# Kernel optimization log

Measured on AMD Instinct MI355X. Metric: run time of the kernel, lower is better.

Reference implementation:

```python
"""Hybrid decoder trunk: DEPTH interleaved layers with sandwich RMSNorm.

Layer i uses token mixer (i mod 2): even layers use multi-scale retention in
chunkwise-recurrent form (RetNet), odd layers use causal differential attention
(Diff-Transformer) with a shared learned T5 relative-position bias. Every layer
is followed by a dense SwiGLU FFN. Each sub-layer is x <- x + RMSNorm_post(f(RMSNorm_pre(x))).

Inputs:  x (BATCH, SEQ, D_MODEL) float32 plus learned parameters.
Output:  (BATCH, SEQ, D_MODEL) float32.
"""
import math
import jax, jax.numpy as jnp
from jax import lax

D_MODEL = 1024
BATCH = 2
SEQ = 8192
DEPTH = 4

N_MIXERS = 2
N_RET_LAYERS = (DEPTH + 1) // 2
N_DIFF_LAYERS = DEPTH // 2
RMS_EPS = 1e-6

RET_HEADS = 4
RET_DK = D_MODEL // RET_HEADS
RET_DV = 2 * RET_DK
RET_CHUNK = 128
ROPE_BASE = 10000.0
RET_IN = 2 * RET_HEADS * RET_DK + 2 * RET_HEADS * RET_DV

DIFF_HEADS = 8
DIFF_DH = D_MODEL // (2 * DIFF_HEADS)
DIFF_DV = 2 * DIFF_DH
DIFF_IN = 4 * DIFF_HEADS * DIFF_DH + DIFF_HEADS * DIFF_DV
Q_BLOCK = 128
NEG_BIG = -1e30

REL_BUCKETS = 32
REL_MAX_EXACT = REL_BUCKETS // 2
REL_MAX_DIST = 128

D_FF = -(-8 * D_MODEL // (3 * 256)) * 256


def rmsnorm(x, g):
    xf = x.astype(jnp.float32)
    y = xf * lax.rsqrt(jnp.mean(xf * xf, axis=-1, keepdims=True) + RMS_EPS)
    return (y * g.astype(jnp.float32)).astype(x.dtype)


def rms_unit(xf):
    return xf * lax.rsqrt(jnp.mean(xf * xf, axis=-1, keepdims=True) + RMS_EPS)


def rotary(x, pos):
    half = x.shape[-1] // 2
    inv = ROPE_BASE ** (-jnp.arange(half, dtype=jnp.float32) / half)
    ang = pos[:, None] * inv[None, :]
    cos, sin = jnp.cos(ang), jnp.sin(ang)
    x1, x2 = x[..., :half], x[..., half:]
    return jnp.concatenate([x1 * cos - x2 * sin, x1 * sin + x2 * cos], axis=-1)


def retention_mixer(h, w_in, w_out):
    B, S, _ = h.shape
    H, C = RET_HEADS, RET_CHUNK
    n_chunks = S // C
    proj = h @ w_in
    q, k, v, gate = jnp.split(
        proj, [H * RET_DK, 2 * H * RET_DK, 2 * H * RET_DK + H * RET_DV], axis=-1)
    pos = jnp.arange(S, dtype=jnp.float32)
    q = q.astype(jnp.float32).reshape(B, S, H, RET_DK).transpose(0, 2, 1, 3)
    k = k.astype(jnp.float32).reshape(B, S, H, RET_DK).transpose(0, 2, 1, 3)
    v = v.astype(jnp.float32).reshape(B, S, H, RET_DV).transpose(0, 2, 1, 3)
    q = rotary(q, pos)
    k = rotary(k, pos) * (RET_DK ** -0.5)

    log_gamma = jnp.log1p(-(2.0 ** (-5.0 - jnp.arange(H, dtype=jnp.float32))))
    idx = jnp.arange(C, dtype=jnp.float32)
    diff = idx[:, None] - idx[None, :]
    decay_mask = jnp.where(diff[None] >= 0,
                           jnp.exp(jnp.maximum(diff, 0.0)[None] * log_gamma[:, None, None]),
                           0.0)
    q_decay = jnp.exp((idx[None, :] + 1.0) * log_gamma[:, None])[None, :, :, None]
    k_decay = jnp.exp((C - 1.0 - idx[None, :]) * log_gamma[:, None])[None, :, :, None]
    chunk_decay = jnp.exp(C * log_gamma)[None, :, None, None]

    def to_chunks(t):
        return t.reshape(B, H, n_chunks, C, t.shape[-1]).transpose(2, 0, 1, 3, 4)

    def step(state, inp):
        qc, kc, vc = inp
        inner = jnp.einsum('bhnd,bhmd->bhnm', qc, kc) * decay_mask[None]
        out = jnp.einsum('bhnm,bhme->bhne', inner, vc)
        out = out + jnp.einsum('bhnd,bhde->bhne', qc, state) * q_decay
        state = state * chunk_decay + jnp.einsum('bhmd,bhme->bhde', kc * k_decay, vc)
        return state, out

    state0 = jnp.zeros((B, H, RET_DK, RET_DV), jnp.float32)
    _, ys = lax.scan(step, state0, (to_chunks(q), to_chunks(k), to_chunks(v)))
    y = ys.transpose(1, 0, 3, 2, 4).reshape(B, S, H, RET_DV)
    y = rms_unit(y).reshape(B, S, H * RET_DV)
    y = y * jax.nn.silu(gate.astype(jnp.float32))
    return y.astype(h.dtype) @ w_out


def t5_causal_bucket(rel):
    n = jnp.maximum(rel, 0)
    nf = jnp.maximum(n, 1).astype(jnp.float32)
    large = REL_MAX_EXACT + (jnp.log(nf / REL_MAX_EXACT)
                             / math.log(REL_MAX_DIST / REL_MAX_EXACT)
                             * (REL_BUCKETS - REL_MAX_EXACT)).astype(jnp.int32)
    large = jnp.minimum(large, REL_BUCKETS - 1)
    return jnp.where(n < REL_MAX_EXACT, n, large)


def diff_attention_mixer(h, w_in, w_out, lam, subln_g, rel_table, lambda_init):
    B, S, _ = h.shape
    H, d = DIFF_HEADS, DIFF_DH
    nb = S // Q_BLOCK
    proj = h @ w_in
    q, k, v = jnp.split(proj, [2 * H * d, 4 * H * d], axis=-1)
    q = q.reshape(B, S, H, 2, d).transpose(0, 2, 3, 1, 4) * (d ** -0.5)
    k = k.reshape(B, S, H, 2, d).transpose(0, 2, 3, 1, 4)
    v = v.reshape(B, S, H, DIFF_DV).transpose(0, 2, 1, 3)
    lamf = lam.astype(jnp.float32)
    lam_full = (jnp.exp(jnp.sum(lamf[0] * lamf[1])) - jnp.exp(jnp.sum(lamf[2] * lamf[3]))
                + lambda_init)
    q_blocks = q.reshape(B, H, 2, nb, Q_BLOCK, d).transpose(3, 0, 1, 2, 4, 5)
    k_pos = jnp.arange(S, dtype=jnp.int32)

    def block(args):
        qb, bi = args
        q_pos = bi * Q_BLOCK + jnp.arange(Q_BLOCK, dtype=jnp.int32)
        rel = q_pos[:, None] - k_pos[None, :]
        bias = rel_table[t5_causal_bucket(rel)].astype(jnp.float32).transpose(2, 0, 1)
        logits = jnp.einsum('bhiqd,bhikd->bhiqk', qb, k).astype(jnp.float32)
        logits = logits + bias[None, :, None]
        logits = jnp.where(rel[None, None, None] >= 0, logits, NEG_BIG)
        p = jax.nn.softmax(logits, axis=-1)
        attn = p[:, :, 0] - lam_full * p[:, :, 1]
        return jnp.einsum('bhqk,bhkd->bhqd', attn.astype(v.dtype), v)

    o = lax.map(block, (q_blocks, jnp.arange(nb, dtype=jnp.int32)))
    o = o.transpose(1, 2, 0, 3, 4).reshape(B, H, S, DIFF_DV)
    o = rmsnorm(o, subln_g) * (1.0 - lambda_init)
    o = o.transpose(0, 2, 1, 3).reshape(B, S, H * DIFF_DV)
    return o @ w_out


def swiglu(h, w_gate, w_up, w_down):
    return (jax.nn.silu(h @ w_gate) * (h @ w_up)) @ w_down


def setup_inputs(seed: int = 0) -> dict:
    key = jax.random.key(seed)
    ks = jax.random.split(key, 12)
    f32 = jnp.float32
    nrm = jax.random.normal
    return {
        "x": nrm(ks[0], (BATCH, SEQ, D_MODEL), f32),
        "norm_gains": 1.0 + 0.05 * nrm(ks[1], (DEPTH, 4, D_MODEL), f32),
        "ret_w_in": nrm(ks[2], (N_RET_LAYERS, D_MODEL, RET_IN), f32) * D_MODEL ** -0.5,
        "ret_w_out": nrm(ks[3], (N_RET_LAYERS, RET_HEADS * RET_DV, D_MODEL), f32)
                     * (RET_HEADS * RET_DV) ** -0.5,
        "diff_w_in": nrm(ks[4], (N_DIFF_LAYERS, D_MODEL, DIFF_IN), f32) * D_MODEL ** -0.5,
        "diff_w_out": nrm(ks[5], (N_DIFF_LAYERS, DIFF_HEADS * DIFF_DV, D_MODEL), f32)
                      * (DIFF_HEADS * DIFF_DV) ** -0.5,
        "diff_lambda": 0.1 * nrm(ks[6], (N_DIFF_LAYERS, 4, DIFF_DH), f32),
        "diff_subln": 1.0 + 0.05 * nrm(ks[7], (N_DIFF_LAYERS, DIFF_DV), f32),
        "rel_bias_table": 0.5 * nrm(ks[8], (REL_BUCKETS, DIFF_HEADS), f32),
        "ffn_w_gate": nrm(ks[9], (DEPTH, D_MODEL, D_FF), f32) * D_MODEL ** -0.5,
        "ffn_w_up": nrm(ks[10], (DEPTH, D_MODEL, D_FF), f32) * D_MODEL ** -0.5,
        "ffn_w_down": nrm(ks[11], (DEPTH, D_FF, D_MODEL), f32) * D_FF ** -0.5,
    }


def reference(x, norm_gains, ret_w_in, ret_w_out, diff_w_in, diff_w_out, diff_lambda,
              diff_subln, rel_bias_table, ffn_w_gate, ffn_w_up, ffn_w_down):
    for i in range(DEPTH):
        g = norm_gains[i]
        h = rmsnorm(x, g[0])
        j = i // N_MIXERS
        if i % N_MIXERS == 0:
            m = retention_mixer(h, ret_w_in[j], ret_w_out[j])
        else:
            lambda_init = 0.8 - 0.6 * math.exp(-0.3 * i)
            m = diff_attention_mixer(h, diff_w_in[j], diff_w_out[j], diff_lambda[j],
                                     diff_subln[j], rel_bias_table, lambda_init)
        x = x + rmsnorm(m, g[1])
        h = rmsnorm(x, g[2])
        x = x + rmsnorm(swiglu(h, ffn_w_gate[i], ffn_w_up[i], ffn_w_down[i]), g[3])
    return x
```

## Files before the change

### kernel.hip

```cpp
#include <hip/hip_runtime.h>
#include <hip/hip_cooperative_groups.h>
#include <cstdio>
#include <cstdint>
namespace cg = cooperative_groups;
namespace pg8 {
#define PG8_LAS __attribute__((address_space(3)))
typedef unsigned short bf16_t;
typedef short bf16x8 __attribute__((ext_vector_type(8)));
typedef float f32x4 __attribute__((ext_vector_type(4)));
typedef unsigned u32x4 __attribute__((ext_vector_type(4)));
constexpr int BM = 256, BK = 64, HALF = 128, HTB = HALF * BK * 2  , STAGE_BYTES = 8 * HTB, NXCD = 8, WGM = 8;

__host__ __device__ __forceinline__ int lds_byte(int r, int c) { const int st = (r >> 4) * 2 + (c >> 5), rr = r & 15, cc = c & 31, ob = rr * 64 + cc * 2; return st * 1024 + (ob ^ (((ob >> 9) & 1) << 5)); }
__host__ __device__ __forceinline__ void stage_rc(int b, int& R, int& C) { const int st = b / 1024, sb = b % 1024, swz = sb ^ (((sb >> 9) & 1) << 5); R = (st >> 1) * 16 + swz / 64; C = (st & 1) * 32 + (swz % 64) / 2; }
__host__ __device__ __forceinline__ int perm32(int rho) { const int n = rho >> 4, i = rho & 15; return 8 * (i >> 2) + 4 * n + (i & 3); }

struct Unit { int pm, pn; };
struct Gemm { const bf16_t* A; const bf16_t* Bt; int M, N, K; };

struct StaticOrder {
    int nM, nN, nwg, G, c;
    __host__ __device__ void init(int M, int N, int G_, int c_) { nM = M / BM; nN = N / BM; nwg = nM * nN; G = G_; c = c_; }
    __host__ __device__ bool next(int i, Unit& u) const {
        const long L = (long)i * G + c; if (L >= nwg) return false;
        int wgid = (int)L; { const int q = nwg / NXCD, r = nwg % NXCD, xcd = wgid % NXCD, off = wgid / NXCD; wgid = (xcd < r ? xcd * (q + 1) : r * (q + 1) + (xcd - r) * q) + off; }
        const int nig = WGM * nN, gid = wgid / nig, fm = gid * WGM, gsz = (nM - fm) < WGM ? (nM - fm) : WGM;
        u.pm = fm + ((wgid % nig) % gsz); u.pn = (wgid % nig) / gsz; return true;
    }
    __device__ __forceinline__ void a_ready(const Unit&) const {}
    __device__ __forceinline__ void done(const Unit&) const {}
};

__device__ __forceinline__ unsigned cvt_pk_bf16(float lo, float hi) { unsigned r; asm volatile("v_cvt_pk_bf16_f32 %0, %1, %2" : "=v"(r) : "v"(lo), "v"(hi)); return r; }
typedef unsigned u32x2 __attribute__((ext_vector_type(2)));
__device__ __forceinline__ float bf2f(unsigned short v) { return __uint_as_float(((unsigned)v) << 16); }
__device__ __forceinline__ unsigned short f2bf1(float f) { unsigned u = __float_as_uint(f); return (unsigned short)((u + 0x7fffu + ((u >> 16) & 1u)) >> 16); }
__device__ __forceinline__ u32x4 pack8(f32x4 a, f32x4 b) { u32x4 w; w.x = cvt_pk_bf16(a[0], a[1]); w.y = cvt_pk_bf16(a[2], a[3]); w.z = cvt_pk_bf16(b[0], b[1]); w.w = cvt_pk_bf16(b[2], b[3]); return w; }
__device__ __forceinline__ float silu_f(float x) { return x * __builtin_amdgcn_rcpf(1.0f + __builtin_amdgcn_exp2f(-1.4426950408889634f * x)); }
__device__ __forceinline__ f32x4 silu4(f32x4 v) { f32x4 o; o[0] = silu_f(v[0]); o[1] = silu_f(v[1]); o[2] = silu_f(v[2]); o[3] = silu_f(v[3]); return o; }
__device__ __forceinline__ void sincos_rad(float ang, float& s, float& c) {
    constexpr double INV2PI = 0.15915494309189533577; constexpr float C_HI = (float)INV2PI; constexpr float C_LO = (float)(INV2PI - (double)C_HI);
    const float hi = ang * C_HI; const float lo = __builtin_fmaf(ang, C_HI, -hi) + ang * C_LO;
    const float fr = (hi - __builtin_rintf(hi)) + lo;
    s = __builtin_amdgcn_sinf(fr); c = __builtin_amdgcn_cosf(fr);
}
constexpr int SEQ_ = 8192;
__device__ __forceinline__ void store_tr16x32(PG8_LAS unsigned char* patch, const f32x4& v0, const f32x4& v1, bf16_t* dst, size_t colstride, int fr, int fq, int lane) {
    PG8_LAS bf16_t* w = (PG8_LAS bf16_t*)(patch + (8 * fq) * 48) + fr;
#pragma unroll
    for (int i = 0; i < 4; ++i) { w[(i) * 24] = f2bf1(v0[i]); w[(4 + i) * 24] = f2bf1(v1[i]); }
    asm volatile("s_waitcnt lgkmcnt(0)" ::: "memory");
    const u32x4 t = *(const PG8_LAS u32x4*)(patch + (lane >> 1) * 48 + (lane & 1) * 16);
    *(u32x4*)(dst + (size_t)(lane >> 1) * colstride + (lane & 1) * 8) = t;
    asm volatile("s_waitcnt lgkmcnt(0)" ::: "memory");
}
struct EpiRetIn {
    static constexpr bool PERM = true, AFTER_DRAIN = false;
    bf16_t *Q, *K, *VT, *G; PG8_LAS unsigned char* patch;
    __device__ __forceinline__ void operator()(const f32x4 (&acc)[2][2][4][2], const Unit& u, int wr, int wc, int fr, int fq) const {
        const int pn = u.pn, jb = wc * 32 + 8 * fq, rowb = u.pm * BM + wr * 64 + fr;
        if (pn < 8) {
            const int h = pn & 3; const bool isK = pn >= 4; bf16_t* dst = isK ? K : Q; const float sc = isK ? 0.0625f : 1.0f;
            float inv[8];
#pragma unroll
            for (int e = 0; e < 8; ++e) inv[e] = __builtin_amdgcn_exp2f(-(float)(jb + e) * (13.287712379549449f / 128.0f));
#pragma unroll
            for (int ai = 0; ai < 2; ++ai)
#pragma unroll
                for (int m = 0; m < 4; ++m) {
                    const int row = rowb + ai * HALF + m * 16, b = row >> 13, s = row & (SEQ_ - 1); const float pos = (float)s;
                    f32x4 o1[2], o2[2];
#pragma unroll
                    for (int n = 0; n < 2; ++n)
#pragma unroll
                        for (int i = 0; i < 4; ++i) { float sn, cs; sincos_rad(pos * inv[4 * n + i], sn, cs); const float x1 = acc[ai][0][m][n][i], x2 = acc[ai][1][m][n][i];
                            o1[n][i] = (x1 * cs - x2 * sn) * sc; o2[n][i] = (x1 * sn + x2 * cs) * sc; }
                    bf16_t* p = dst + ((size_t)((b * 4 + h) * SEQ_ + s)) * 256 + jb;
                    *(u32x4*)p = pack8(o1[0], o1[1]); *(u32x4*)(p + 128) = pack8(o2[0], o2[1]);
                }
        } else if (pn < 16) {
            const int h = (pn - 8) >> 1, eb0 = ((pn - 8) & 1) * 256 + wc * 32, lane = fr + 16 * fq;
#pragma unroll
            for (int ai = 0; ai < 2; ++ai)
#pragma unroll
                for (int m = 0; m < 4; ++m) {
                    int row0 = u.pm * BM + wr * 64 + ai * HALF + m * 16; asm volatile("" : "+s"(row0)); const int b = row0 >> 13, s0 = row0 & (SEQ_ - 1);
#pragma unroll
                    for (int bj = 0; bj < 2; ++bj) store_tr16x32(patch, acc[ai][bj][m][0], acc[ai][bj][m][1], VT + ((size_t)((b * 4 + h) * 512 + eb0 + 128 * bj)) * SEQ_ + s0, SEQ_, fr, fq, lane);
                }
        } else {
            const int cb = (pn - 16) * 256 + jb;
#pragma unroll
            for (int ai = 0; ai < 2; ++ai)
#pragma unroll
                for (int m = 0; m < 4; ++m) {
                    const int row = rowb + ai * HALF + m * 16;
#pragma unroll
                    for (int bj = 0; bj < 2; ++bj) *(u32x4*)(G + (size_t)row * 2048 + cb + 128 * bj) = pack8(silu4(acc[ai][bj][m][0]), silu4(acc[ai][bj][m][1]));
                }
        }
    }
};
struct EpiDiffIn {
    static constexpr bool PERM = true, AFTER_DRAIN = false;
    bf16_t *Q, *K, *VT; float qscale; PG8_LAS unsigned char* patch;
    __device__ __forceinline__ void operator()(const f32x4 (&acc)[2][2][4][2], const Unit& u, int wr, int wc, int fr, int fq) const {
        const int pn = u.pn, jb = wc * 32 + 8 * fq, rowb = u.pm * BM + wr * 64 + fr;
        if (pn < 8) {
            bf16_t* dst = pn < 4 ? Q : K; const float sc = pn < 4 ? qscale : 1.0f; const int cb = (pn & 3) * 256 + jb;
#pragma unroll
            for (int ai = 0; ai < 2; ++ai)
#pragma unroll
                for (int m = 0; m < 4; ++m) {
                    const int row = rowb + ai * HALF + m * 16;
#pragma unroll
                    for (int bj = 0; bj < 2; ++bj) *(u32x4*)(dst + (size_t)row * 1024 + cb + 128 * bj) = pack8(acc[ai][bj][m][0] * sc, acc[ai][bj][m][1] * sc);
                }
        } else {
            const int lane = fr + 16 * fq;
#pragma unroll
            for (int ai = 0; ai < 2; ++ai)
#pragma unroll
                for (int m = 0; m < 4; ++m) {
                    int row0 = u.pm * BM + wr * 64 + ai * HALF + m * 16; asm volatile("" : "+s"(row0)); const int b = row0 >> 13, s0 = row0 & (SEQ_ - 1);
#pragma unroll
                    for (int bj = 0; bj < 2; ++bj) { const int h = (pn - 8) * 2 + bj;
                        store_tr16x32(patch, acc[ai][bj][m][0], acc[ai][bj][m][1], VT + ((size_t)((b * 8 + h) * 128 + wc * 32)) * SEQ_ + s0, SEQ_, fr, fq, lane); }
                }
        }
    }
};
struct EpiSwiGLU {
    static constexpr bool PERM = true, AFTER_DRAIN = false;
    bf16_t* ACT;
    __device__ __forceinline__ void operator()(const f32x4 (&acc)[2][2][4][2], const Unit& u, int wr, int wc, int fr, int fq) const {
        const int cb = u.pn * 128 + wc * 32 + 8 * fq, rowb = u.pm * BM + wr * 64 + fr;
#pragma unroll
        for (int ai = 0; ai < 2; ++ai)
#pragma unroll
            for (int m = 0; m < 4; ++m) {
                const int row = rowb + ai * HALF + m * 16;
                *(u32x4*)(ACT + (size_t)row * 2816 + cb) = pack8(silu4(acc[ai][0][m][0]) * acc[ai][1][m][0], silu4(acc[ai][0][m][1]) * acc[ai][1][m][1]);
            }
    }
};
struct EpiNormResNorm {
    static constexpr bool PERM = false, AFTER_DRAIN = true;
    const float* base; float* out; bf16_t* xn; const float* g1; const float* g2;
    float* xbuf;
    unsigned* cnt;
    float eps; int dry;
    __device__ __forceinline__ void fused(f32x4 (&acc)[2][2][4][2], const Unit& u, int wr, int wc, int fr, int fq, PG8_LAS unsigned char* lds, int wid, int lane) const {
        typedef float f32x2v __attribute__((ext_vector_type(2)));
        PG8_LAS f32x4* P = (PG8_LAS f32x4*)lds;
        PG8_LAS f32x2v* S = (PG8_LAS f32x2v*)(lds + 16384);
        const int col0 = u.pn * BM + wc * 32 + 4 * fq;
        f32x4 gv[2][2];
#pragma unroll
        for (int bj = 0; bj < 2; ++bj)
#pragma unroll
            for (int n = 0; n < 2; ++n) gv[bj][n] = *(const f32x4*)(g1 + col0 + bj * HALF + n * 16);
#pragma unroll
        for (int ai = 0; ai < 2; ++ai)
#pragma unroll
            for (int m = 0; m < 4; ++m) { const int r = ai * HALF + wr * 64 + m * 16 + fr; const size_t off = (size_t)(u.pm * BM + r) * 1024 + col0;
                float s0 = 0.f, s1 = 0.f, s2 = 0.f, s3 = 0.f;
#pragma unroll
                for (int bj = 0; bj < 2; ++bj)
#pragma unroll
                    for (int n = 0; n < 2; ++n) { const f32x4 bs = *(const f32x4*)(base + off + bj * HALF + n * 16), a = acc[ai][bj][m][n], ag = a * gv[bj][n];
                        s0 += (a[0] * a[0] + a[1] * a[1]) + (a[2] * a[2] + a[3] * a[3]); s1 += (bs[0] * bs[0] + bs[1] * bs[1]) + (bs[2] * bs[2] + bs[3] * bs[3]);
                        s2 += (bs[0] * ag[0] + bs[1] * ag[1]) + (bs[2] * ag[2] + bs[3] * ag[3]); s3 += (ag[0] * ag[0] + ag[1] * ag[1]) + (ag[2] * ag[2] + ag[3] * ag[3]); }
                s0 += __shfl_xor(s0, 16); s0 += __shfl_xor(s0, 32); s1 += __shfl_xor(s1, 16); s1 += __shfl_xor(s1, 32);
                s2 += __shfl_xor(s2, 16); s2 += __shfl_xor(s2, 32); s3 += __shfl_xor(s3, 16); s3 += __shfl_xor(s3, 32);
                if (fq == 0) P[r * 4 + wc] = (f32x4){s0, s1, s2, s3};
                if (m & 1) asm volatile("" ::: "memory"); }
        asm volatile("s_waitcnt lgkmcnt(0)" ::: "memory"); __builtin_amdgcn_s_barrier(); asm volatile("" ::: "memory");
        const int row = wid * 32 + (lane & 31);
        if (lane < 32) {
            const f32x4 t = (P[row * 4 + 0] + P[row * 4 + 1]) + (P[row * 4 + 2] + P[row * 4 + 3]);
            float* slot = xbuf + ((size_t)(u.pm * BM + row) * 4 + u.pn);
#pragma unroll
            for (int c = 0; c < 4; ++c) __hip_atomic_store(slot + (size_t)c * 16384 * 4, t[c], __ATOMIC_RELAXED, __HIP_MEMORY_SCOPE_AGENT);
        }
        asm volatile("s_waitcnt vmcnt(0)" ::: "memory");
        if (lane == 0) __hip_atomic_fetch_add(cnt + 64 * u.pm, 1u, __ATOMIC_RELAXED, __HIP_MEMORY_SCOPE_AGENT);
        if (wid == 0) {
            unsigned spins = 0;
            for (;;) {
                if ((unsigned)__builtin_amdgcn_readfirstlane(__hip_atomic_load(cnt + 64 * u.pm, __ATOMIC_RELAXED, __HIP_MEMORY_SCOPE_AGENT)) >= 32u) break;
                if (++spins > (1u << 24)) break;
                __builtin_amdgcn_s_sleep(1);
            }
            __builtin_amdgcn_fence(__ATOMIC_ACQUIRE, "agent");
        }
        asm volatile("s_waitcnt vmcnt(0) lgkmcnt(0)" ::: "memory"); __builtin_amdgcn_s_barrier(); asm volatile("" ::: "memory");
        if (lane < 32) {
            const float* slot = xbuf + (size_t)(u.pm * BM + row) * 4; float q[4];
#pragma unroll
            for (int c = 0; c < 4; ++c) { float v = 0.f;
#pragma unroll
                for (int t = 0; t < 4; ++t) v += __hip_atomic_load(slot + (size_t)c * 16384 * 4 + t, __ATOMIC_RELAXED, __HIP_MEMORY_SCOPE_AGENT);
                q[c] = v; }
            const float r1 = 1.0f / sqrtf(q[0] * (1.0f / 1024.0f) + eps);
            const float ss2 = q[1] + (r1 + r1) * q[2] + r1 * r1 * q[3];
            S[row] = (f32x2v){r1, 1.0f / sqrtf(fmaxf(ss2, 0.f) * (1.0f / 1024.0f) + eps)};
        }
        asm volatile("s_waitcnt lgkmcnt(0)" ::: "memory"); __builtin_amdgcn_s_barrier(); asm volatile("" ::: "memory");
#pragma unroll
        for (int ai = 0; ai < 2; ++ai)
#pragma unroll
            for (int m = 0; m < 4; ++m) { const int r = ai * HALF + wr * 64 + m * 16 + fr; const f32x2v sr = S[r]; const size_t off = (size_t)(u.pm * BM + r) * 1024 + col0;
#pragma unroll
                for (int bj = 0; bj < 2; ++bj)
#pragma unroll
                    for (int n = 0; n < 2; ++n) { const f32x4 bs = *(const f32x4*)(base + off + bj * HALF + n * 16); const f32x4 x1 = bs + acc[ai][bj][m][n] * sr.x * gv[bj][n];
                        const f32x4 o = x1 * sr.y * *(const f32x4*)(g2 + col0 + bj * HALF + n * 16); u32x2 w; w.x = cvt_pk_bf16(o[0], o[1]); w.y = cvt_pk_bf16(o[2], o[3]);
                        if (!dry || x1[0] == 1.2345e38f) { *(f32x4*)(out + off + bj * HALF + n * 16) = x1; *(u32x2*)(xn + off + bj * HALF + n * 16) = w; } }
                if (m & 1) asm volatile("" ::: "memory"); }
    }
};

struct EpiNull {
    static constexpr bool PERM = false, AFTER_DRAIN = true;
    float* sink;
    __device__ __forceinline__ void fused(f32x4 (&acc)[2][2][4][2], const Unit& u, int wr, int wc, int fr, int fq, PG8_LAS unsigned char* lds, int wid, int lane) const {
        float t = 0.f;
#pragma unroll
        for (int ai = 0; ai < 2; ++ai)
#pragma unroll
            for (int bj = 0; bj < 2; ++bj)
#pragma unroll
                for (int m = 0; m < 4; ++m)
#pragma unroll
                    for (int n = 0; n < 2; ++n) t += (acc[ai][bj][m][n][0] + acc[ai][bj][m][n][1]) + (acc[ai][bj][m][n][2] + acc[ai][bj][m][n][3]);
        if (t == 1.2345e38f) sink[0] = t;
    }
};
template <class Epi, class Sched, bool ALIGN_EPI = false, bool SP2 = false>
__device__ __forceinline__ void gemm_phase(PG8_LAS unsigned char* lds, const Gemm g, const Sched& S, const Epi& E) {
    int tid_ = threadIdx.x; asm volatile("" : "+v"(tid_)); const int tid = tid_, wid = __builtin_amdgcn_readfirstlane(tid >> 6), lane = tid & 63, wr = wid >> 2, wc = wid & 3, fr = lane & 15, fq = lane >> 4;
    const int K = g.K, nt = K / BK;
    unsigned voffA[2], voffB[2];
#pragma unroll
    for (int i = 0; i < 2; ++i) { int R, C; stage_rc(tid * 16 + i * 8192, R, C); const int Rb = Epi::PERM ? ((R & ~31) + perm32(R & 31)) : R;
        voffA[i] = (unsigned)(R * K + C) * 2u; voffB[i] = (unsigned)(Rb * K + C) * 2u; }
    const size_t kstep = (size_t)(BK * 2);
    const size_t hstep = (size_t)HALF * K * 2;
    const size_t tstep = 2 * hstep;
    const unsigned ldsw = (unsigned)wid * 1024u;
    const int aoff = lds_byte(wr * 64 + fr, fq * 8), boff = lds_byte(wc * 32 + fr, fq * 8);
#define PG8_SA(b, h) (((b) * 2 + (h)) * HTB)
#define PG8_SB(b, h) ((4 + (b) * 2 + (h)) * HTB)
#define PG8_STAGE(bufoff, gbase, voff) do { _Pragma("unroll") for (int _i = 0; _i < 2; ++_i) \
        __builtin_amdgcn_global_load_lds((const unsigned*)((const char*)(gbase) + (voff)[_i]), (PG8_LAS unsigned*)(lds + (bufoff) + ldsw + _i * 8192), 16, 0, 0); } while (0)
#define PG8_LDA(dst, b, h) do { _Pragma("unroll") for (int m = 0; m < 4; ++m) _Pragma("unroll") for (int k = 0; k < 2; ++k) dst[m][k] = *(const PG8_LAS bf16x8*)(lds + PG8_SA(b, h) + aoff + m * 2048 + k * 1024); } while (0)
#define PG8_LDB(dst, b, h) do { _Pragma("unroll") for (int n = 0; n < 2; ++n) _Pragma("unroll") for (int k = 0; k < 2; ++k) dst[n][k] = *(const PG8_LAS bf16x8*)(lds + PG8_SB(b, h) + boff + n * 2048 + k * 1024); } while (0)
#define PG8_MMA(ai, bj, At, Bt) do { __builtin_amdgcn_s_setprio(1); _Pragma("unroll") for (int m = 0; m < 4; ++m) _Pragma("unroll") for (int n = 0; n < 2; ++n) _Pragma("unroll") for (int k = 0; k < 2; ++k) \
        acc[ai][bj][m][n] = __builtin_amdgcn_mfma_f32_16x16x32_bf16(Bt[n][k], At[m][k], acc[ai][bj][m][n], 0, 0, 0); __builtin_amdgcn_s_setprio(0); } while (0)
#define PG8_WAIT_V(n) asm volatile("s_waitcnt vmcnt(" #n ")" ::: "memory")
#define PG8_WAIT_L(n) asm volatile("s_waitcnt lgkmcnt(" #n ")" ::: "memory")
#define PG8_BAR __builtin_amdgcn_s_barrier()
#define PG8_SCHED __builtin_amdgcn_sched_barrier(0)
    Unit cur, nxt; int ui = 0;
    if (!S.next(0, cur)) return;
    f32x4 acc[2][2][4][2];
#pragma unroll
    for (int a = 0; a < 2; ++a)
#pragma unroll
        for (int b = 0; b < 2; ++b)
#pragma unroll
            for (int m = 0; m < 4; ++m)
#pragma unroll
                for (int n = 0; n < 2; ++n) acc[a][b][m][n] = (f32x4){0.f, 0.f, 0.f, 0.f};
    bf16x8 At[4][2], B0[2][2], B1[2][2];
    const char* cA = (const char*)g.A + (size_t)cur.pm * tstep; const char* cB = (const char*)g.Bt + (size_t)cur.pn * tstep;
    S.a_ready(cur);
    if constexpr (SP2) {
        PG8_STAGE(PG8_SB(0, 0), cB, voffB); PG8_STAGE(PG8_SB(0, 1), cB + hstep, voffB); PG8_STAGE(PG8_SA(0, 0), cA, voffA); PG8_STAGE(PG8_SA(0, 1), cA + hstep, voffA);
        if (wr == 1) PG8_BAR;
        PG8_WAIT_V(2); PG8_BAR;
        PG8_STAGE(PG8_SB(1, 0), cB + kstep, voffB); PG8_STAGE(PG8_SA(1, 0), cA + kstep, voffA); PG8_STAGE(PG8_SB(1, 1), cB + hstep + kstep, voffB);
        PG8_WAIT_V(6); PG8_BAR;
    } else {
        PG8_STAGE(PG8_SB(0, 0), cB, voffB); PG8_STAGE(PG8_SA(0, 0), cA, voffA); PG8_STAGE(PG8_SB(0, 1), cB + hstep, voffB); PG8_STAGE(PG8_SA(0, 1), cA + hstep, voffA);
        if (wr == 1) PG8_BAR;
        PG8_WAIT_V(4); PG8_BAR;
        PG8_STAGE(PG8_SB(1, 0), cB + kstep, voffB); PG8_STAGE(PG8_SA(1, 0), cA + kstep, voffA); PG8_STAGE(PG8_SB(1, 1), cB + hstep + kstep, voffB);
        PG8_WAIT_V(6); PG8_BAR;
    }
    for (;;) {
        const bool has_next = S.next(ui + 1, nxt);
        const char* nA = has_next ? (const char*)g.A + (size_t)nxt.pm * tstep : cA; const char* nB = has_next ? (const char*)g.Bt + (size_t)nxt.pn * tstep : cB;
        for (int t = 0; t < nt; t += 2) {
            const bool last = (t == nt - 2);
            const char* a1 = cA + (size_t)(t + 1) * kstep;
            const char* a2 = last ? nA : cA + (size_t)(t + 2) * kstep; const char* b2 = last ? nB : cB + (size_t)(t + 2) * kstep;
            const char* a3 = a2 + kstep; const char* b3 = b2 + kstep;
            if (last && has_next) S.a_ready(nxt);
            if constexpr (SP2) {
            PG8_LDB(B0, 0, 0); PG8_LDB(B1, 0, 1); PG8_SCHED; PG8_LDA(At, 0, 0); PG8_STAGE(PG8_SA(1, 1), a1 + hstep, voffA);
            PG8_WAIT_V(8); PG8_WAIT_L(0); PG8_BAR; PG8_MMA(0, 0, At, B0); PG8_MMA(0, 1, At, B1); PG8_BAR; PG8_SCHED;
            PG8_LDA(At, 0, 1); PG8_STAGE(PG8_SB(0, 0), b2, voffB); PG8_STAGE(PG8_SB(0, 1), b2 + hstep, voffB); PG8_STAGE(PG8_SA(0, 0), a2, voffA);
            PG8_WAIT_V(8); PG8_WAIT_L(0); PG8_BAR; PG8_MMA(1, 0, At, B0); PG8_MMA(1, 1, At, B1); PG8_BAR; PG8_SCHED;
            PG8_LDB(B0, 1, 0); PG8_LDB(B1, 1, 1); PG8_SCHED; PG8_LDA(At, 1, 0); PG8_STAGE(PG8_SA(0, 1), a2 + hstep, voffA);
            PG8_WAIT_V(8); PG8_WAIT_L(0); PG8_BAR; PG8_MMA(0, 0, At, B0); PG8_MMA(0, 1, At, B1); PG8_BAR; PG8_SCHED;
            PG8_LDA(At, 1, 1); PG8_STAGE(PG8_SB(1, 0), b3, voffB); PG8_STAGE(PG8_SB(1, 1), b3 + hstep, voffB); PG8_STAGE(PG8_SA(1, 0), a3, voffA);
            PG8_WAIT_V(8); PG8_WAIT_L(0); PG8_BAR; PG8_MMA(1, 0, At, B0); PG8_MMA(1, 1, At, B1); PG8_BAR; PG8_SCHED;
            } else {
            PG8_LDB(B0, 0, 0); PG8_SCHED; PG8_LDA(At, 0, 0); PG8_STAGE(PG8_SA(1, 1), a1 + hstep, voffA);
            PG8_WAIT_L(8); PG8_BAR; PG8_WAIT_L(0); PG8_MMA(0, 0, At, B0); PG8_BAR; PG8_SCHED;
            PG8_LDB(B1, 0, 1); PG8_STAGE(PG8_SB(0, 0), b2, voffB);
            PG8_BAR; PG8_WAIT_L(0); PG8_MMA(0, 1, At, B1); PG8_BAR;
            PG8_LDA(At, 0, 1); PG8_STAGE(PG8_SA(0, 0), a2, voffA);
            PG8_BAR; PG8_WAIT_L(0); PG8_MMA(1, 0, At, B0); PG8_BAR; PG8_SCHED;
            PG8_STAGE(PG8_SB(0, 1), b2 + hstep, voffB);
            PG8_WAIT_V(6); PG8_BAR; PG8_MMA(1, 1, At, B1); PG8_BAR;
            PG8_LDB(B0, 1, 0); PG8_SCHED; PG8_LDA(At, 1, 0); PG8_STAGE(PG8_SA(0, 1), a2 + hstep, voffA);
            PG8_WAIT_L(8); PG8_BAR; PG8_WAIT_L(0); PG8_MMA(0, 0, At, B0); PG8_BAR; PG8_SCHED;
            PG8_LDB(B1, 1, 1); PG8_STAGE(PG8_SB(1, 0), b3, voffB);
            PG8_BAR; PG8_WAIT_L(0); PG8_MMA(0, 1, At, B1); PG8_BAR;
            PG8_LDA(At, 1, 1); PG8_STAGE(PG8_SA(1, 0), a3, voffA);
            PG8_BAR; PG8_WAIT_L(0); PG8_MMA(1, 0, At, B0); PG8_BAR; PG8_SCHED;
            PG8_STAGE(PG8_SB(1, 1), b3 + hstep, voffB);
            PG8_WAIT_V(6); PG8_BAR; PG8_MMA(1, 1, At, B1); PG8_BAR;
            }
        }
        if constexpr (ALIGN_EPI) { if (wr == 0) PG8_BAR; }
        if constexpr (!Epi::AFTER_DRAIN) { E(acc, cur, wr, wc, fr, fq); S.done(cur); }
        if (!has_next) break;
#pragma unroll
        for (int a = 0; a < 2; ++a)
#pragma unroll
            for (int b = 0; b < 2; ++b)
#pragma unroll
                for (int m = 0; m < 4; ++m)
#pragma unroll
                    for (int n = 0; n < 2; ++n) acc[a][b][m][n] = (f32x4){0.f, 0.f, 0.f, 0.f};
        cur = nxt; cA = nA; cB = nB; ++ui;
        if constexpr (ALIGN_EPI) { if (wr == 1) PG8_BAR; }
    }
    PG8_WAIT_V(0);
    if constexpr (!ALIGN_EPI) { if (wr == 0) PG8_BAR; }
    PG8_BAR;
    if constexpr (Epi::AFTER_DRAIN) { E.fused(acc, cur, wr, wc, fr, fq, lds, wid, lane); S.done(cur); }
#undef PG8_SA
#undef PG8_SB
#undef PG8_STAGE
#undef PG8_LDA
#undef PG8_LDB
#undef PG8_MMA
#undef PG8_WAIT_V
#undef PG8_WAIT_L
#undef PG8_BAR
#undef PG8_SCHED
}
}
#ifndef ATT_LOCKSTEP
#define ATT_LOCKSTEP 0
#endif
#ifndef PROBE_DUP
#define PROBE_DUP 0
#endif

#define LAS __attribute__((address_space(3)))
typedef unsigned short bf16;
typedef unsigned v4u __attribute__((ext_vector_type(4)));
typedef float f32x4 __attribute__((ext_vector_type(4)));
using pg8::bf2f; using pg8::f2bf1;
constexpr int NWAVES = 8, NTHR = 512, GRID = 256;
constexpr int SEQ = 8192, D = 1024, M = 2 * SEQ, FF = 2816, DEPTH = 4;
constexpr int RET_IN = 6144, DIFF_IN = 3072;
constexpr float RMS_EPS = 1e-6f;
constexpr float LOG2E = 1.4426950408889634f;
constexpr size_t MiB = 1u << 20;
constexpr size_t WS_CTL = 0, CTL_ZERO_BYTES = 1 * MiB;
constexpr size_t WS_TAB = 640 * 1024;
constexpr size_t WS_X = 1 * MiB;
constexpr size_t WS_WIN = 2 * MiB, WS_WOUT = 14 * MiB, WS_WGU = 18 * MiB, WS_WDN = 29 * MiB;
constexpr size_t WS_Q = 35 * MiB, WS_K = 67 * MiB, WS_VT = 99 * MiB, WS_G = 163 * MiB, WS_ST = 227 * MiB, WS_END = 291 * MiB;
constexpr size_t WS_XN = WS_ST, WS_ACT = WS_K;
constexpr int CW_BAR = 131072;
constexpr int CW_CNT = 1024;
constexpr int LDS_BYTES = 147456;
#ifndef MFMA_SCAN
#define MFMA_SCAN 1
#endif
#ifndef MFMA_ROUT
#define MFMA_ROUT 1
#endif
#ifndef MFMA_ATTN
#define MFMA_ATTN 1
#endif
#ifndef PER_PHASE_LAUNCH
#define PER_PHASE_LAUNCH 1
#endif
#ifndef NAIVE_MIXERS
#define NAIVE_MIXERS 0
#endif

struct Args { const float* in[12]; float* out; unsigned char* ws; };

__device__ __forceinline__ unsigned pk2(float lo, float hi) { return (unsigned)f2bf1(lo) | ((unsigned)f2bf1(hi) << 16); }
__device__ __forceinline__ float wave_sum(float v) {
#pragma unroll
    for (int o = 1; o < 64; o <<= 1) v += __shfl_xor(v, o);
    return v;
}
__device__ __forceinline__ float dot8(v4u a, v4u b) {
    float s = 0.f;
#pragma unroll
    for (int i = 0; i < 4; ++i) { s += __uint_as_float(a[i] << 16) * __uint_as_float(b[i] << 16); s += __uint_as_float(a[i] & 0xffff0000u) * __uint_as_float(b[i] & 0xffff0000u); }
    return s;
}
struct TrItem { const float* W; int Nsrc, K, k0, c0, r0; };
__device__ __forceinline__ void tr_load(float (&v)[32], const TrItem& t, int lane) {
#pragma unroll
    for (int i = 0; i < 32; ++i) { const int kk = 2 * i + (lane >> 5); v[i] = t.W[(size_t)(t.k0 + kk) * t.Nsrc + t.c0 + (lane & 31)]; }
}
__device__ __forceinline__ void tr_finish(const float (&v)[32], const TrItem& t, bf16* WT, LAS float* scr, int lane) {
#pragma unroll
    for (int i = 0; i < 32; ++i) { const int kk = 2 * i + (lane >> 5); scr[kk * 33 + (lane & 31)] = v[i]; }
    asm volatile("s_waitcnt lgkmcnt(0)" ::: "memory");
    const int c = lane & 7;
#pragma unroll
    for (int j = 0; j < 4; ++j) { const int n = (lane >> 3) + 8 * j; const LAS float* s = scr + (8 * c) * 33 + n;
        v4u o; o.x = pk2(s[0 * 33], s[1 * 33]); o.y = pk2(s[2 * 33], s[3 * 33]); o.z = pk2(s[4 * 33], s[5 * 33]); o.w = pk2(s[6 * 33], s[7 * 33]);
        *(v4u*)(WT + (size_t)(t.r0 + n) * t.K + t.k0 + 8 * c) = o; }
    asm volatile("s_waitcnt lgkmcnt(0)" ::: "memory");
}
__device__ __forceinline__ TrItem item_plain(const float* W, int K, int N, int it) { const int nblk = N / 32, kb = it / nblk, nb = it % nblk; return TrItem{W, N, K, 64 * kb, 32 * nb, 32 * nb}; }
__device__ __forceinline__ TrItem item_gu(const float* Wg, const float* Wu, int it) { const int nblk = FF / 32, nit = (D / 64) * nblk, which = it >= nit, r = which ? it - nit : it, kb = r / nblk, nb = r % nblk, c0 = 32 * nb;
    return TrItem{which ? Wu : Wg, FF, D, 64 * kb, c0, 256 * (c0 >> 7) + 128 * which + (c0 & 127)}; }
#define CONV_LOOP(NIT, ITEM, WT) do { const int nit_ = (NIT); float va_[32], vb_[32]; int it_ = gw; \
        if (it_ < nit_) { const TrItem ta_ = ITEM(it_); tr_load(va_, ta_, lane); } \
        while (it_ < nit_) { \
            { const TrItem ta_ = ITEM(it_); const int nx_ = it_ + ngw; if (nx_ < nit_) { const TrItem tb_ = ITEM(nx_); tr_load(vb_, tb_, lane); } tr_finish(va_, ta_, (WT), scr, lane); it_ = nx_; } \
            if (it_ >= nit_) break; \
            { const TrItem tb_ = ITEM(it_); const int nx_ = it_ + ngw; if (nx_ < nit_) { const TrItem ta_ = ITEM(nx_); tr_load(va_, ta_, lane); } tr_finish(vb_, tb_, (WT), scr, lane); it_ = nx_; } \
        } } while (0)
__device__ __forceinline__ void conv_plain(const float* W, int K, int N, bf16* WT, LAS float* scr, int gw, int ngw, int lane) {
#define ITEM_(i) item_plain(W, K, N, (i))
    for (int rep_ = 0; rep_ < ((PROBE_DUP & 256) ? 2 : 1); ++rep_) CONV_LOOP((K / 64) * (N / 32), ITEM_, WT);
#undef ITEM_
}
__device__ __forceinline__ void conv_gu(const float* Wg, const float* Wu, bf16* WT, LAS float* scr, int gw, int ngw, int lane) {
#define ITEM_(i) item_gu(Wg, Wu, (i))
    for (int rep_ = 0; rep_ < ((PROBE_DUP & 256) ? 2 : 1); ++rep_) CONV_LOOP(2 * (D / 64) * (FF / 32), ITEM_, WT);
#undef ITEM_
}
__device__ __forceinline__ void rms_row_to_bf16(const float* xrow, const float* g, bf16* orow, int lane) {
    const f32x4* xr = (const f32x4*)xrow + lane; const f32x4* gr = (const f32x4*)g + lane;
    f32x4 v[4]; float s2 = 0.f;
#pragma unroll
    for (int j = 0; j < 4; ++j) { v[j] = xr[64 * j]; s2 += (v[j].x * v[j].x + v[j].y * v[j].y) + (v[j].z * v[j].z + v[j].w * v[j].w); }
    const float rstd = 1.f / sqrtf(wave_sum(s2) * (1.f / D) + RMS_EPS);
    unsigned long long* o8 = (unsigned long long*)orow + lane;
#pragma unroll
    for (int j = 0; j < 4; ++j) { const f32x4 gg = gr[64 * j]; o8[64 * j] = (unsigned long long)pk2(v[j].x * rstd * gg.x, v[j].y * rstd * gg.y) | ((unsigned long long)pk2(v[j].z * rstd * gg.z, v[j].w * rstd * gg.w) << 32); }
}

__device__ __forceinline__ float head_log2_gamma(int h) { return __builtin_log2f(1.0f - __builtin_exp2f(-5.0f - (float)h)); }
__device__ __forceinline__ void ret_scan_naive(const bf16* K, const bf16* VT, bf16* ST) {
    const int gid = blockIdx.x * NTHR + threadIdx.x;
    const int bh = gid >> 14, rem = gid & 16383, e = rem >> 5, d0 = (rem & 31) * 8;
    const float lg2 = head_log2_gamma(bh & 3), cd = __builtin_exp2f(256.f * lg2);
    float st[8];
#pragma unroll
    for (int j = 0; j < 8; ++j) st[j] = 0.f;
    const bf16* vt = VT + ((size_t)(bh * 512 + e)) * SEQ; const bf16* kp = K + (size_t)bh * SEQ * 256 + d0;
    for (int c2 = 0; c2 < 32; ++c2) {
        v4u o; o.x = pk2(st[0], st[1]); o.y = pk2(st[2], st[3]); o.z = pk2(st[4], st[5]); o.w = pk2(st[6], st[7]);
        *(v4u*)(ST + (((size_t)(bh * 32 + c2)) * 512 + e) * 256 + d0) = o;
#pragma unroll
        for (int j = 0; j < 8; ++j) st[j] *= cd;
        for (int m = 0; m < 256; ++m) { const int t = c2 * 256 + m; const float v = bf2f(vt[t]) * __builtin_exp2f((float)(255 - m) * lg2);
            const v4u kk = *(const v4u*)(kp + (size_t)t * 256);
#pragma unroll
            for (int i = 0; i < 4; ++i) { st[2 * i] += v * __uint_as_float(kk[i] << 16); st[2 * i + 1] += v * __uint_as_float(kk[i] & 0xffff0000u); } }
    }
}
__device__ __forceinline__ void ret_out_naive(LAS unsigned char* lds, const bf16* Q, const bf16* K, const bf16* VT, bf16* GY, const bf16* ST) {
    LAS bf16* Qs = (LAS bf16*)lds; LAS bf16* In = (LAS bf16*)(lds + 128 * 264 * 2); LAS float* ss = (LAS float*)(lds + 2 * 128 * 264 * 2);
    const int tid = threadIdx.x;
    for (int task = blockIdx.x; task < 512; task += gridDim.x) {
        const int bh = task >> 6, c = task & 63, h = bh & 3, odd = c & 1, nk = odd ? 256 : 128, sh = odd ? 8 : 7, tk0 = (c & ~1) * 128, tq0 = c * 128;
        const float lg2 = head_log2_gamma(h);
        __syncthreads();
#pragma unroll
        for (int i = 0; i < 8; ++i) { const int ch = tid + NTHR * i, r = ch >> 5, cc = ch & 31; *(LAS v4u*)(Qs + r * 264 + cc * 8) = *(const v4u*)(Q + ((size_t)(bh * SEQ + tq0 + r)) * 256 + cc * 8); }
        __syncthreads();
        for (int idx = tid; idx < 128 * nk; idx += NTHR) { const int n = idx >> sh, m = idx & (nk - 1), dist = (tq0 + n) - (tk0 + m); float val = 0.f;
            if (dist >= 0) { const bf16* kp = K + ((size_t)(bh * SEQ + tk0 + m)) * 256; float dot = 0.f;
                for (int d8 = 0; d8 < 32; ++d8) dot += dot8(*(const v4u*)(kp + d8 * 8), *(const LAS v4u*)(Qs + n * 264 + d8 * 8));
                val = dot * __builtin_exp2f((float)dist * lg2); }
            In[n * 264 + m] = f2bf1(val); }
        __syncthreads();
        const int n = tid & 127, eq = tid >> 7; const float qdec = __builtin_exp2f((float)(n + 1 + odd * 128) * lg2); float ssq = 0.f;
        const size_t grow = ((size_t)((bh >> 2) * SEQ + tq0 + n)) * 2048 + h * 512;
        for (int ee = 0; ee < 128; ++ee) { const int e = eq * 128 + ee;
            const bf16* vt = VT + ((size_t)(bh * 512 + e)) * SEQ + tk0; float a = 0.f;
            for (int m8 = 0; m8 < nk / 8; ++m8) a += dot8(*(const v4u*)(vt + m8 * 8), *(const LAS v4u*)(In + n * 264 + m8 * 8));
            const bf16* sp = ST + (((size_t)(bh * 32 + (c >> 1))) * 512 + e) * 256; float cr = 0.f;
            for (int d8 = 0; d8 < 32; ++d8) cr += dot8(*(const v4u*)(sp + d8 * 8), *(const LAS v4u*)(Qs + n * 264 + d8 * 8));
            a += qdec * cr; ssq += a * a;
            GY[grow + e] = f2bf1(a * bf2f(GY[grow + e])); }
        ss[eq * 128 + n] = ssq;
        __syncthreads();
        const float rstd = 1.0f / sqrtf(((ss[n] + ss[128 + n]) + (ss[256 + n] + ss[384 + n])) * (1.0f / 512.0f) + RMS_EPS);
        for (int ee = 0; ee < 128; ++ee) { const int e = eq * 128 + ee; GY[grow + e] = f2bf1(bf2f(GY[grow + e]) * rstd); }
    }
}
__device__ __forceinline__ void attn_naive(LAS unsigned char* lds, const bf16* Qd, const bf16* Kd, const bf16* VTd, bf16* Od, const float* lut, float lam, const float* subln, float outscale) {
    LAS float* ss = (LAS float*)lds; LAS bf16* Qs = (LAS bf16*)(lds + 2048);
    const int tid = threadIdx.x, lane = tid & 63, eg = tid >> 6;
    const int w = blockIdx.x, bh = w & 15, g = w >> 4, b = bh >> 3, h = bh & 7;
    for (int ui = 0; ui < 8; ++ui) {
        const int pr = ui >> 1, qb = (ui & 1) ? (32 * pr + 31 - g) : (32 * pr + g);
        const int q = qb * 64 + lane; const size_t qrow = (size_t)(b * SEQ + q);
        __syncthreads();
        if (eg == 0) {
#pragma unroll
            for (int i = 0; i < 16; ++i) *(LAS v4u*)(Qs + lane * 136 + i * 8) = *(const v4u*)(Qd + qrow * 1024 + h * 128 + i * 8);
        }
        __syncthreads();
        const LAS bf16* qv = Qs + lane * 136;
        float o1[16], o2[16], m1 = -1e30f, m2 = -1e30f, l1 = 0.f, l2 = 0.f;
#pragma unroll
        for (int j = 0; j < 16; ++j) { o1[j] = 0.f; o2[j] = 0.f; }
        const int kend = qb * 64 + 64;
        for (int k0 = 0; k0 < kend; k0 += 8) {
            float s1[8], s2[8];
#pragma unroll
            for (int kk = 0; kk < 8; ++kk) { const int key = k0 + kk; const bf16* kp = Kd + ((size_t)(b * SEQ + key)) * 1024 + h * 128; float d1 = 0.f, d2 = 0.f;
#pragma unroll
                for (int i = 0; i < 8; ++i) { d1 += dot8(*(const LAS v4u*)(qv + i * 8), *(const v4u*)(kp + i * 8)); d2 += dot8(*(const LAS v4u*)(qv + 64 + i * 8), *(const v4u*)(kp + 64 + i * 8)); }
                const int rel = q - key; const int idx = rel < 0 ? 0 : (rel > 127 ? 127 : rel); const float bias = lut[h * 128 + idx];
                s1[kk] = rel >= 0 ? d1 + bias : -1e30f; s2[kk] = rel >= 0 ? d2 + bias : -1e30f; asm volatile("" ::: "memory"); }
            float mx1 = m1, mx2 = m2;
#pragma unroll
            for (int kk = 0; kk < 8; ++kk) { mx1 = fmaxf(mx1, s1[kk]); mx2 = fmaxf(mx2, s2[kk]); }
            const float f1 = __builtin_amdgcn_exp2f(m1 - mx1), f2 = __builtin_amdgcn_exp2f(m2 - mx2); m1 = mx1; m2 = mx2; l1 *= f1; l2 *= f2;
#pragma unroll
            for (int j = 0; j < 16; ++j) { o1[j] *= f1; o2[j] *= f2; }
#pragma unroll
            for (int kk = 0; kk < 8; ++kk) { s1[kk] = __builtin_amdgcn_exp2f(s1[kk] - mx1); s2[kk] = __builtin_amdgcn_exp2f(s2[kk] - mx2); l1 += s1[kk]; l2 += s2[kk]; }
#pragma unroll
            for (int j = 0; j < 16; ++j) { const v4u vv = *(const v4u*)(VTd + ((size_t)(bh * 128 + eg * 16 + j)) * SEQ + k0);
#pragma unroll
                for (int i = 0; i < 4; ++i) { const float vl = __uint_as_float(vv[i] << 16), vh = __uint_as_float(vv[i] & 0xffff0000u);
                    o1[j] += s1[2 * i] * vl + s1[2 * i + 1] * vh; o2[j] += s2[2 * i] * vl + s2[2 * i + 1] * vh; } }
        }
        float ssq = 0.f; const float r1 = 1.0f / l1, r2 = lam / l2;
#pragma unroll
        for (int j = 0; j < 16; ++j) { o1[j] = o1[j] * r1 - o2[j] * r2; ssq += o1[j] * o1[j]; }
        __syncthreads();
        ss[eg * 64 + lane] = ssq;
        __syncthreads();
        float sst = 0.f;
#pragma unroll
        for (int i = 0; i < 8; ++i) sst += ss[i * 64 + lane];
        const float rstd = outscale / sqrtf(sst * (1.0f / 128.0f) + RMS_EPS);
#pragma unroll
        for (int j = 0; j < 16; ++j) Od[qrow * 1024 + h * 128 + eg * 16 + j] = f2bf1(o1[j] * rstd * subln[eg * 16 + j]);
    }
}

typedef short bf16x8_t __attribute__((ext_vector_type(8)));
typedef float f32x16 __attribute__((ext_vector_type(16)));
typedef unsigned v2u __attribute__((ext_vector_type(2)));
typedef float f32x2 __attribute__((ext_vector_type(2)));
#define MFMA32(a, b, c) __builtin_amdgcn_mfma_f32_32x32x16_bf16((a), (b), (c), 0, 0, 0)
__device__ __forceinline__ int crow(int i, int hh) { return (i & 3) + 8 * (i >> 2) + 4 * hh; }
__device__ __forceinline__ float xhalf_max(float v) { const auto rr = __builtin_amdgcn_permlane32_swap(__float_as_uint(v), __float_as_uint(v), false, false); return fmaxf(__uint_as_float(rr[0]), __uint_as_float(rr[1])); }
__device__ __forceinline__ float xhalf_sum(float v) { const auto rr = __builtin_amdgcn_permlane32_swap(__float_as_uint(v), __float_as_uint(v), false, false); return __uint_as_float(rr[0]) + __uint_as_float(rr[1]); }
__device__ __forceinline__ float max3f(float a, float b, float c) { float r; asm("v_max3_f32 %0, %1, %2, %3" : "=v"(r) : "v"(a), "v"(b), "v"(c)); return r; }
__device__ __forceinline__ unsigned cvtpk(float lo, float hi) { return pg8::cvt_pk_bf16(lo, hi); }
__device__ __forceinline__ bf16x8_t pack_frag(const f32x16& p, int s) {
    v4u w; w.x = cvtpk(p[8 * s + 0], p[8 * s + 1]); w.y = cvtpk(p[8 * s + 2], p[8 * s + 3]); w.z = cvtpk(p[8 * s + 4], p[8 * s + 5]); w.w = cvtpk(p[8 * s + 6], p[8 * s + 7]);
    return __builtin_bit_cast(bf16x8_t, w);
}
constexpr int AT_KSTR = 136, AT_VSTR = 68, AT_KBUF = 64 * AT_KSTR * 2, AT_VBUF = 128 * AT_VSTR * 2;
constexpr int AT_VOFF = 2 * AT_KBUF, AT_LUT = AT_VOFF + 2 * AT_VBUF;
template <int AMODE = 0> __device__ __forceinline__ void attn_mfma(const int tid, const int bid, LAS unsigned char* lds, const bf16* Qd, const bf16* Kd, const bf16* VTd, bf16* Od, const float* lutg, const float* rel_tab, float lam, const float* subln, float outscale) {
    const int lane = tid & 63, r = lane & 31, hh = lane >> 5;
    const int wave = __builtin_amdgcn_readfirstlane(tid >> 6), mi = wave & 1, g = wave >> 1;
    const int w = bid, bh = w & 15, g16 = w >> 4, b = bh >> 3, h = bh & 7;
    LAS float* lut = (LAS float*)(lds + AT_LUT); LAS float* ex = (LAS float*)lds;
    const float NEG = -1e30f;
    __syncthreads();
    if (tid < 128) lut[tid] = lutg[h * 128 + tid] - rel_tab[31 * 8 + h] * LOG2E;
    const bf16* kg = Kd + ((size_t)(b * SEQ)) * 1024 + h * 128 + (size_t)(tid >> 4) * 1024 + (tid & 15) * 8;
    const bf16* vg = VTd + ((size_t)(bh * 128 + (tid >> 3))) * SEQ + (tid & 7) * 8;
    const int kso = ((tid >> 4) * AT_KSTR + (tid & 15) * 8) * 2, vso = AT_VOFF + ((tid >> 3) * AT_VSTR + (tid & 7) * 8) * 2;
    for (int ui = 0; ui < 4; ++ui) {
        const int qb = ui == 0 ? g16 : (ui == 1 ? 31 - g16 : (ui == 2 ? 32 + g16 : 63 - g16));
        const int qw = qb * 128 + 32 * g, NT = 2 * qb + 2, qabs = qw + r;
        const bf16* qp = Qd + ((size_t)(b * SEQ + qabs)) * 1024 + h * 128 + 64 * mi + 8 * hh;
        bf16x8_t qf[4];
#pragma unroll
        for (int ds = 0; ds < 4; ++ds) qf[ds] = *(const bf16x8_t*)(qp + 16 * ds);
        f32x16 o[4];
#pragma unroll
        for (int dt = 0; dt < 4; ++dt)
#pragma unroll
            for (int i = 0; i < 16; ++i) o[dt][i] = 0.f;
        float mref = 0.f, l = 0.f; bool first = true;
        v4u kr0, kr1, vr0, vr1;
        const int NTw = (qw + 31) / 64 + 1 < NT ? (qw + 31) / 64 + 1 : NT;
        const bool isY = wave >= 4;
#define AT_LOADK(t) do { kr0 = *(const v4u*)(kg + (size_t)(t) * 64 * 1024); kr1 = *(const v4u*)(kg + (size_t)(t) * 64 * 1024 + 32 * 1024); } while (0)
#define AT_LOADV(t) do { vr0 = *(const v4u*)(vg + (t) * 64); vr1 = *(const v4u*)(vg + (size_t)64 * SEQ + (t) * 64); } while (0)
#define AT_STOREK(bf) do { *(LAS v4u*)(lds + (bf) * AT_KBUF + kso) = kr0; *(LAS v4u*)(lds + (bf) * AT_KBUF + kso + 32 * AT_KSTR * 2) = kr1; } while (0)
#define AT_STOREV(bf) do { *(LAS v2u*)(lds + (bf) * AT_VBUF + vso) = (v2u){vr0.x, vr0.y}; *(LAS v2u*)(lds + (bf) * AT_VBUF + vso + 8) = (v2u){vr0.z, vr0.w}; \
        *(LAS v2u*)(lds + (bf) * AT_VBUF + vso + 64 * AT_VSTR * 2) = (v2u){vr1.x, vr1.y}; *(LAS v2u*)(lds + (bf) * AT_VBUF + vso + 64 * AT_VSTR * 2 + 8) = (v2u){vr1.z, vr1.w}; } while (0)
#define AT_SB __builtin_amdgcn_sched_barrier(0)
#define AT_PVB(bv) do { const LAS unsigned char* vb_ = lds + AT_VOFF + (bv) * AT_VBUF + (r * AT_VSTR + 4 * hh) * 2; v4u fa0, fb0, fa1, fb1, fa2, fb2; { const LAS unsigned char* a_ = vb_ + 0 * 32 * AT_VSTR * 2 + 0 * 32; const v2u l0 = *(const LAS v2u*)a_, h0 = *(const LAS v2u*)(a_ + 16), l1 = *(const LAS v2u*)(a_ + 32 * AT_VSTR * 2), h1 = *(const LAS v2u*)(a_ + 32 * AT_VSTR * 2 + 16); fa0 = (v4u){l0.x, l0.y, h0.x, h0.y}; fb0 = (v4u){l1.x, l1.y, h1.x, h1.y}; } AT_SB; { const LAS unsigned char* a_ = vb_ + 2 * 32 * AT_VSTR * 2 + 0 * 32; const v2u l0 = *(const LAS v2u*)a_, h0 = *(const LAS v2u*)(a_ + 16), l1 = *(const LAS v2u*)(a_ + 32 * AT_VSTR * 2), h1 = *(const LAS v2u*)(a_ + 32 * AT_VSTR * 2 + 16); fa1 = (v4u){l0.x, l0.y, h0.x, h0.y}; fb1 = (v4u){l1.x, l1.y, h1.x, h1.y}; } AT_SB; { const LAS unsigned char* a_ = vb_ + 0 * 32 * AT_VSTR * 2 + 1 * 32; const v2u l0 = *(const LAS v2u*)a_, h0 = *(const LAS v2u*)(a_ + 16), l1 = *(const LAS v2u*)(a_ + 32 * AT_VSTR * 2), h1 = *(const LAS v2u*)(a_ + 32 * AT_VSTR * 2 + 16); fa2 = (v4u){l0.x, l0.y, h0.x, h0.y}; fb2 = (v4u){l1.x, l1.y, h1.x, h1.y}; } AT_SB; { __builtin_amdgcn_s_setprio(1); o[0] = MFMA32(__builtin_bit_cast(bf16x8_t, fa0), pb0, o[0]); o[1] = MFMA32(__builtin_bit_cast(bf16x8_t, fb0), pb0, o[1]); __builtin_amdgcn_s_setprio(0); } AT_SB; { const LAS unsigned char* a_ = vb_ + 2 * 32 * AT_VSTR * 2 + 1 * 32; const v2u l0 = *(const LAS v2u*)a_, h0 = *(const LAS v2u*)(a_ + 16), l1 = *(const LAS v2u*)(a_ + 32 * AT_VSTR * 2), h1 = *(const LAS v2u*)(a_ + 32 * AT_VSTR * 2 + 16); fa0 = (v4u){l0.x, l0.y, h0.x, h0.y}; fb0 = (v4u){l1.x, l1.y, h1.x, h1.y}; } AT_SB; { __builtin_amdgcn_s_setprio(1); o[2] = MFMA32(__builtin_bit_cast(bf16x8_t, fa1), pb0, o[2]); o[3] = MFMA32(__builtin_bit_cast(bf16x8_t, fb1), pb0, o[3]); __builtin_amdgcn_s_setprio(0); } AT_SB; { const LAS unsigned char* a_ = vb_ + 0 * 32 * AT_VSTR * 2 + 2 * 32; const v2u l0 = *(const LAS v2u*)a_, h0 = *(const LAS v2u*)(a_ + 16), l1 = *(const LAS v2u*)(a_ + 32 * AT_VSTR * 2), h1 = *(const LAS v2u*)(a_ + 32 * AT_VSTR * 2 + 16); fa1 = (v4u){l0.x, l0.y, h0.x, h0.y}; fb1 = (v4u){l1.x, l1.y, h1.x, h1.y}; } AT_SB; { __builtin_amdgcn_s_setprio(1); o[0] = MFMA32(__builtin_bit_cast(bf16x8_t, fa2), pb1, o[0]); o[1] = MFMA32(__builtin_bit_cast(bf16x8_t, fb2), pb1, o[1]); __builtin_amdgcn_s_setprio(0); } AT_SB; { const LAS unsigned char* a_ = vb_ + 2 * 32 * AT_VSTR * 2 + 2 * 32; const v2u l0 = *(const LAS v2u*)a_, h0 = *(const LAS v2u*)(a_ + 16), l1 = *(const LAS v2u*)(a_ + 32 * AT_VSTR * 2), h1 = *(const LAS v2u*)(a_ + 32 * AT_VSTR * 2 + 16); fa2 = (v4u){l0.x, l0.y, h0.x, h0.y}; fb2 = (v4u){l1.x, l1.y, h1.x, h1.y}; } AT_SB; { __builtin_amdgcn_s_setprio(1); o[2] = MFMA32(__builtin_bit_cast(bf16x8_t, fa0), pb1, o[2]); o[3] = MFMA32(__builtin_bit_cast(bf16x8_t, fb0), pb1, o[3]); __builtin_amdgcn_s_setprio(0); } AT_SB; { const LAS unsigned char* a_ = vb_ + 0 * 32 * AT_VSTR * 2 + 3 * 32; const v2u l0 = *(const LAS v2u*)a_, h0 = *(const LAS v2u*)(a_ + 16), l1 = *(const LAS v2u*)(a_ + 32 * AT_VSTR * 2), h1 = *(const LAS v2u*)(a_ + 32 * AT_VSTR * 2 + 16); fa0 = (v4u){l0.x, l0.y, h0.x, h0.y}; fb0 = (v4u){l1.x, l1.y, h1.x, h1.y}; } AT_SB; { __builtin_amdgcn_s_setprio(1); o[0] = MFMA32(__builtin_bit_cast(bf16x8_t, fa1), pb2, o[0]); o[1] = MFMA32(__builtin_bit_cast(bf16x8_t, fb1), pb2, o[1]); __builtin_amdgcn_s_setprio(0); } AT_SB; { const LAS unsigned char* a_ = vb_ + 2 * 32 * AT_VSTR * 2 + 3 * 32; const v2u l0 = *(const LAS v2u*)a_, h0 = *(const LAS v2u*)(a_ + 16), l1 = *(const LAS v2u*)(a_ + 32 * AT_VSTR * 2), h1 = *(const LAS v2u*)(a_ + 32 * AT_VSTR * 2 + 16); fa1 = (v4u){l0.x, l0.y, h0.x, h0.y}; fb1 = (v4u){l1.x, l1.y, h1.x, h1.y}; } AT_SB; { __builtin_amdgcn_s_setprio(1); o[2] = MFMA32(__builtin_bit_cast(bf16x8_t, fa2), pb2, o[2]); o[3] = MFMA32(__builtin_bit_cast(bf16x8_t, fb2), pb2, o[3]); __builtin_amdgcn_s_setprio(0); } AT_SB; { __builtin_amdgcn_s_setprio(1); o[0] = MFMA32(__builtin_bit_cast(bf16x8_t, fa0), pb3, o[0]); o[1] = MFMA32(__builtin_bit_cast(bf16x8_t, fb0), pb3, o[1]); __builtin_amdgcn_s_setprio(0); } AT_SB; { __builtin_amdgcn_s_setprio(1); o[2] = MFMA32(__builtin_bit_cast(bf16x8_t, fa1), pb3, o[2]); o[3] = MFMA32(__builtin_bit_cast(bf16x8_t, fb1), pb3, o[3]); __builtin_amdgcn_s_setprio(0); } AT_SB; } while (0)
#define AT_QKB(bk) do { const LAS unsigned char* kb_ = lds + (bk) * AT_KBUF + (r * AT_KSTR + 64 * mi + 8 * hh) * 2; v4u fa0, fb0, fa1, fb1, fa2, fb2; { fa0 = *(const LAS v4u*)(kb_ + 0 * 32); fb0 = *(const LAS v4u*)(kb_ + 32 * AT_KSTR * 2 + 0 * 32); } AT_SB; { fa1 = *(const LAS v4u*)(kb_ + 1 * 32); fb1 = *(const LAS v4u*)(kb_ + 32 * AT_KSTR * 2 + 1 * 32); } AT_SB; { fa2 = *(const LAS v4u*)(kb_ + 2 * 32); fb2 = *(const LAS v4u*)(kb_ + 32 * AT_KSTR * 2 + 2 * 32); } AT_SB; { __builtin_amdgcn_s_setprio(1); p0 = MFMA32(__builtin_bit_cast(bf16x8_t, fa0), qf[0], p0); p1 = MFMA32(__builtin_bit_cast(bf16x8_t, fb0), qf[0], p1); __builtin_amdgcn_s_setprio(0); } AT_SB; { fa0 = *(const LAS v4u*)(kb_ + 3 * 32); fb0 = *(const LAS v4u*)(kb_ + 32 * AT_KSTR * 2 + 3 * 32); } AT_SB; { __builtin_amdgcn_s_setprio(1); p0 = MFMA32(__builtin_bit_cast(bf16x8_t, fa1), qf[1], p0); p1 = MFMA32(__builtin_bit_cast(bf16x8_t, fb1), qf[1], p1); __builtin_amdgcn_s_setprio(0); } AT_SB; { __builtin_amdgcn_s_setprio(1); p0 = MFMA32(__builtin_bit_cast(bf16x8_t, fa2), qf[2], p0); p1 = MFMA32(__builtin_bit_cast(bf16x8_t, fb2), qf[2], p1); __builtin_amdgcn_s_setprio(0); } AT_SB; { __builtin_amdgcn_s_setprio(1); p0 = MFMA32(__builtin_bit_cast(bf16x8_t, fa0), qf[3], p0); p1 = MFMA32(__builtin_bit_cast(bf16x8_t, fb0), qf[3], p1); __builtin_amdgcn_s_setprio(0); } AT_SB; } while (0)
#define AT_SOFTMAX(t) do { const int k0 = (t) * 64; \
        if (qw - k0 - 63 < 113) { \
            _Pragma("unroll") for (int i = 0; i < 16; ++i) { const int rel0 = qabs - (k0 + crow(i, hh)), rel1 = rel0 - 32; \
                p0[i] = rel0 < 0 ? NEG : p0[i] + lut[rel0 > 127 ? 127 : rel0]; p1[i] = rel1 < 0 ? NEG : p1[i] + lut[rel1 > 127 ? 127 : rel1]; } } \
        float mt = max3f(p0[0], p0[1], p1[0]), mu = max3f(p0[2], p0[3], p1[1]); mt = max3f(mt, p1[2], p1[3]); \
        _Pragma("unroll") for (int i = 4; i < 16; i += 4) { mt = max3f(mt, p0[i], p0[i + 1]); mu = max3f(mu, p0[i + 2], p0[i + 3]); mt = max3f(mt, p1[i], p1[i + 1]); mu = max3f(mu, p1[i + 2], p1[i + 3]); } \
        mt = xhalf_max(fmaxf(mt, mu)) - mref; \
        if (__any(first ? 1 : (mt > 6.0f))) { \
            const float dl = first ? mt : fmaxf(mt, 0.f), alpha = first ? 1.0f : __builtin_amdgcn_exp2f(-dl); mref += dl; l *= alpha; \
            _Pragma("unroll") for (int dt = 0; dt < 4; ++dt) _Pragma("unroll") for (int i = 0; i < 16; ++i) o[dt][i] *= alpha; \
            first = false; } \
        { f32x2 ls2 = {0.f, 0.f}; const f32x2 nm = {-mref, -mref}; \
          _Pragma("unroll") for (int i = 0; i < 16; i += 2) { f32x2 a = (f32x2){p0[i], p0[i + 1]} + nm, b = (f32x2){p1[i], p1[i + 1]} + nm; \
              a.x = __builtin_amdgcn_exp2f(a.x); a.y = __builtin_amdgcn_exp2f(a.y); b.x = __builtin_amdgcn_exp2f(b.x); b.y = __builtin_amdgcn_exp2f(b.y); \
              p0[i] = a.x; p0[i + 1] = a.y; p1[i] = b.x; p1[i + 1] = b.y; ls2 += a; ls2 += b; } \
          l += ls2.x + ls2.y; } \
        pb0 = pack_frag(p0, 0); pb1 = pack_frag(p0, 1); pb2 = pack_frag(p1, 0); pb3 = pack_frag(p1, 1); } while (0)
#if ATT_LOCKSTEP
        __syncthreads();
        AT_LOADK(0); AT_LOADV(0); AT_STOREK(0); AT_STOREV(0);
        __syncthreads();
        for (int t = 0; t < NT; ++t) {
            f32x16 p0, p1; bf16x8_t pb0, pb1, pb2, pb3;
#pragma unroll
            for (int i = 0; i < 16; ++i) { p0[i] = 0.f; p1[i] = 0.f; }
            if (t + 1 < NT) { AT_LOADK(t + 1); AT_LOADV(t + 1); }
            if (t < NTw) { AT_QKB(t & 1); AT_SOFTMAX(t); AT_PVB(t & 1); }
            if (t + 1 < NT) { AT_STOREK((t + 1) & 1); AT_STOREV((t + 1) & 1); }
            __syncthreads();
        }
        (void)isY;
#else
        __syncthreads();
        AT_LOADK(0); AT_LOADV(0); AT_STOREK(0); AT_STOREV(0); AT_LOADK(1); AT_STOREK(1);
        __syncthreads();
        if (isY) __syncthreads();
        for (int t = 0; t < NT; ++t) {
            f32x16 p0, p1; bf16x8_t pb0, pb1, pb2, pb3;
#pragma unroll
            for (int i = 0; i < 16; ++i) { p0[i] = 0.f; p1[i] = 0.f; }
            if (t < NTw) AT_QKB(t & 1);
            if (!(AMODE & 4) && t >= 1) { if (t + 1 < NT) AT_STOREK((t + 1) & 1); if (t < NT) AT_STOREV(t & 1); }
            __syncthreads();
            if (!(AMODE & 4)) { if (t + 2 < NT) AT_LOADK(t + 2); if (t + 1 < NT) AT_LOADV(t + 1); }
            if (t < NTw) {
                AT_SOFTMAX(t);
                __syncthreads();
                AT_PVB(t & 1);
            } else __syncthreads();
        }
        __syncthreads();
        if (!isY) __syncthreads();
#endif
#undef AT_LOADK
#undef AT_LOADV
#undef AT_STOREK
#undef AT_STOREV
#undef AT_SB
#undef AT_PVB
#undef AT_QKB
#undef AT_SOFTMAX
        l = xhalf_sum(l);
        const float linv = 1.0f / l;
        if (mi == 1) { const float sc = lam * linv;
#pragma unroll
            for (int dt = 0; dt < 4; ++dt)
#pragma unroll
                for (int i = 0; i < 16; ++i) ex[g * 4096 + (32 * dt + crow(i, hh)) * 32 + r] = o[dt][i] * sc; }
        __syncthreads();
        if (mi == 0) { float ssq = 0.f;
#pragma unroll
            for (int dt = 0; dt < 4; ++dt)
#pragma unroll
                for (int i = 0; i < 16; ++i) { const float v = o[dt][i] * linv - ex[g * 4096 + (32 * dt + crow(i, hh)) * 32 + r]; o[dt][i] = v; ssq += v * v; }
            ssq += __shfl_xor(ssq, 32);
            const float rstd = outscale / sqrtf(ssq * (1.0f / 128.0f) + RMS_EPS);
            bf16* op = Od + ((size_t)(b * SEQ + qabs)) * 1024 + h * 128 + 4 * hh;
#pragma unroll
            for (int dt = 0; dt < 4; ++dt)
#pragma unroll
                for (int i4 = 0; i4 < 4; ++i4) { const int dv = 32 * dt + 8 * i4; const f32x4 sg = *(const f32x4*)(subln + dv + 4 * hh);
                    v2u wv; wv.x = cvtpk(o[dt][4 * i4] * rstd * sg[0], o[dt][4 * i4 + 1] * rstd * sg[1]); wv.y = cvtpk(o[dt][4 * i4 + 2] * rstd * sg[2], o[dt][4 * i4 + 3] * rstd * sg[3]);
                    *(v2u*)(op + dv) = wv; }
        }
    }
}

constexpr int R1_STR = 264;
constexpr int R1_TILE = 64 * R1_STR * 2;
__device__ __forceinline__ void ret_scan_mfma(const int tid, const int bid, LAS unsigned char* lds, const bf16* K, const bf16* VT, bf16* ST) {
    const int lane = tid & 63, r = lane & 31, hh = lane >> 5, wave = __builtin_amdgcn_readfirstlane(tid >> 6);
    const int w = bid, bh = w & 7, eb = w >> 5, db = (w >> 3) & 3, h = bh & 3;
    const float lg2 = head_log2_gamma(h), cd = __builtin_exp2f(256.f * lg2);
    const bf16* vg = VT + ((size_t)(bh * 512 + eb * 64 + (tid >> 5))) * SEQ + (tid & 31) * 8;
    const bf16* kg = K + ((size_t)(bh * SEQ + lane)) * 256 + db * 64 + wave * 8;
    v4u vrA[4], krA[4], vrB[4], krB[4];
#define R1_LOAD(vr, kr, c2) do { _Pragma("unroll") for (int i = 0; i < 4; ++i) { vr[i] = *(const v4u*)(vg + (size_t)(16 * i) * SEQ + (c2) * 256); kr[i] = *(const v4u*)(kg + (size_t)((c2) * 256 + 64 * i) * 256); } } while (0)
#define R1_STORE(vr, kr, bf) do { _Pragma("unroll") for (int i = 0; i < 4; ++i) { \
        *(LAS v4u*)(lds + (bf) * R1_TILE + (((tid >> 5) + 16 * i) * R1_STR + (tid & 31) * 8) * 2) = vr[i]; \
        const int m_ = lane + 64 * i; const float kd_ = __builtin_amdgcn_exp2f((float)(255 - m_) * lg2); \
        LAS bf16* kt_ = (LAS bf16*)(lds + (2 + (bf)) * R1_TILE) + (wave * 8) * R1_STR + m_; \
        _Pragma("unroll") for (int q_ = 0; q_ < 4; ++q_) { kt_[(2 * q_) * R1_STR] = f2bf1(__uint_as_float(kr[i][q_] << 16) * kd_); kt_[(2 * q_ + 1) * R1_STR] = f2bf1(__uint_as_float(kr[i][q_] & 0xffff0000u) * kd_); } } } while (0)
    f32x16 acc;
#pragma unroll
    for (int i = 0; i < 16; ++i) acc[i] = 0.f;
    const int et2 = wave & 1, dt2 = (wave >> 1) & 1;
#define R1_COMPUTE(c2) do { if (wave < 4) { \
            bf16* sp = ST + (((size_t)(bh * 32 + (c2))) * 512 + eb * 64 + 32 * et2) * 256 + db * 64 + 32 * dt2 + r; \
            _Pragma("unroll") for (int i = 0; i < 16; ++i) { sp[(size_t)crow(i, hh) * 256] = f2bf1(acc[i]); acc[i] *= cd; } \
            const LAS unsigned char* ab = lds + ((c2) & 1) * R1_TILE + ((32 * et2 + r) * R1_STR + 8 * hh) * 2; \
            const LAS unsigned char* bb = lds + (2 + ((c2) & 1)) * R1_TILE + ((32 * dt2 + r) * R1_STR + 8 * hh) * 2; \
            bf16x8_t fa[16], fb[16]; \
            _Pragma("unroll") for (int ks = 0; ks < 16; ++ks) { fa[ks] = *(const LAS bf16x8_t*)(ab + ks * 32); fb[ks] = *(const LAS bf16x8_t*)(bb + ks * 32); } \
            _Pragma("unroll") for (int ks = 0; ks < 16; ++ks) acc = MFMA32(fa[ks], fb[ks], acc); } } while (0)
    __syncthreads();
    R1_LOAD(vrA, krA, 0); R1_LOAD(vrB, krB, 1); R1_STORE(vrA, krA, 0);
    __syncthreads();
    for (int c2 = 0; c2 < 32; c2 += 2) {
        if (c2 + 2 < 32) R1_LOAD(vrA, krA, c2 + 2);
        R1_COMPUTE(c2);
        R1_STORE(vrB, krB, 1);
        __syncthreads();
        if (c2 + 3 < 32) R1_LOAD(vrB, krB, c2 + 3);
        R1_COMPUTE(c2 + 1);
        if (c2 + 2 < 32) R1_STORE(vrA, krA, 0);
        __syncthreads();
    }
#undef R1_COMPUTE
#undef R1_LOAD
#undef R1_STORE
}
constexpr int R2_STR = 264, R2_PB = 128 * R2_STR * 2, R2_SOFF = R2_PB, R2_SBUF = 512 * 64, R2_SS = R2_SOFF + 2 * R2_SBUF;
__device__ __forceinline__ void ret_out_mfma(const int tid, const int bid, LAS unsigned char* lds, const bf16* Q, const bf16* K, const bf16* VT, bf16* GY, const bf16* ST, const int dry = 0) {
    const int wave = __builtin_amdgcn_readfirstlane(tid >> 6), nt = wave & 3, eh = wave >> 2;
    LAS float* ssp = (LAS float*)(lds + R2_SS);
#define R2_IDS int t_ = tid; asm volatile("" : "+v"(t_)); const int lane = t_ & 63, r = lane & 31, hh = lane >> 5; \
    const int srow = t_ >> 2, sc4 = t_ & 3, sso = R2_SOFF + srow * 64 + ((sc4 ^ ((srow >> 2) & 3)) * 16), fsw = (r >> 2) & 3, fro = R2_SOFF + (256 * eh + r) * 64; \
    (void)lane; (void)srow; (void)sc4; (void)sso; (void)fsw; (void)fro; (void)hh;
    for (int task = bid; task < 512; task += gridDim.x) {
        const int bh = task >> 6, c = (task & 63) ^ (task >> 8), h = bh & 3, odd = c & 1, tk0 = (c & ~1) * 128, tq0 = c * 128;
        const float lg2 = head_log2_gamma(h);
        f32x16 acc[8];
#pragma unroll
        for (int et = 0; et < 8; ++et)
#pragma unroll
            for (int i = 0; i < 16; ++i) acc[et][i] = 0.f;
        v4u srA[4], srB[4];
#define R2_QG (Q + ((size_t)(bh * SEQ + tq0 + 32 * nt + r)) * 256 + 8 * hh)
#define R2_LOADS(sr, src, rstride, sl) do { _Pragma("unroll") for (int i = 0; i < 4; ++i) sr[i] = *(const v4u*)((src) + (size_t)(srow + 128 * i) * (rstride) + 32 * (sl) + 8 * sc4); } while (0)
#define R2_STORES(sr, bf) do { _Pragma("unroll") for (int i = 0; i < 4; ++i) *(LAS v4u*)(lds + (bf) * R2_SBUF + sso + 128 * i * 64) = sr[i]; } while (0)
#define R2_AFRAG(bf, et, ksl) (*(const LAS bf16x8_t*)(lds + (bf) * R2_SBUF + fro + (et) * 32 * 64 + (((2 * (ksl) + hh) ^ fsw) * 16)))
#define R2_SB __builtin_amdgcn_sched_barrier(0)
#define R2_SLICE(bf, b0, b1) do { const int bf_ = (bf); const bf16x8_t b0_ = (b0), b1_ = (b1); bf16x8_t fa0, fb0, fa1, fb1, fa2, fb2; { fa0 = R2_AFRAG(bf_, 0, 0); fb0 = R2_AFRAG(bf_, 0, 1); } R2_SB; { fa1 = R2_AFRAG(bf_, 1, 0); fb1 = R2_AFRAG(bf_, 1, 1); } R2_SB; { fa2 = R2_AFRAG(bf_, 2, 0); fb2 = R2_AFRAG(bf_, 2, 1); } R2_SB; { acc[0] = MFMA32(fa0, b0_, acc[0]); acc[0] = MFMA32(fb0, b1_, acc[0]); } R2_SB; { fa0 = R2_AFRAG(bf_, 3, 0); fb0 = R2_AFRAG(bf_, 3, 1); } R2_SB; { acc[1] = MFMA32(fa1, b0_, acc[1]); acc[1] = MFMA32(fb1, b1_, acc[1]); } R2_SB; { fa1 = R2_AFRAG(bf_, 4, 0); fb1 = R2_AFRAG(bf_, 4, 1); } R2_SB; { acc[2] = MFMA32(fa2, b0_, acc[2]); acc[2] = MFMA32(fb2, b1_, acc[2]); } R2_SB; { fa2 = R2_AFRAG(bf_, 5, 0); fb2 = R2_AFRAG(bf_, 5, 1); } R2_SB; { acc[3] = MFMA32(fa0, b0_, acc[3]); acc[3] = MFMA32(fb0, b1_, acc[3]); } R2_SB; { fa0 = R2_AFRAG(bf_, 6, 0); fb0 = R2_AFRAG(bf_, 6, 1); } R2_SB; { acc[4] = MFMA32(fa1, b0_, acc[4]); acc[4] = MFMA32(fb1, b1_, acc[4]); } R2_SB; { fa1 = R2_AFRAG(bf_, 7, 0); fb1 = R2_AFRAG(bf_, 7, 1); } R2_SB; { acc[5] = MFMA32(fa2, b0_, acc[5]); acc[5] = MFMA32(fb2, b1_, acc[5]); } R2_SB; { acc[6] = MFMA32(fa0, b0_, acc[6]); acc[6] = MFMA32(fb0, b1_, acc[6]); } R2_SB; { acc[7] = MFMA32(fa1, b0_, acc[7]); acc[7] = MFMA32(fb1, b1_, acc[7]); } R2_SB; } while (0)
        { R2_IDS const bf16* qg = R2_QG; const bf16* src = ST + (((size_t)(bh * 32 + (c >> 1))) * 512) * 256;
          __syncthreads();
          bf16x8_t qA0, qA1, qB0, qB1;
          R2_LOADS(srA, src, 256, 0); qA0 = *(const bf16x8_t*)(qg); qA1 = *(const bf16x8_t*)(qg + 16);
          R2_LOADS(srB, src, 256, 1); qB0 = *(const bf16x8_t*)(qg + 32); qB1 = *(const bf16x8_t*)(qg + 48);
          R2_STORES(srA, 0);
          __syncthreads();
          for (int sl = 0; sl < 8; sl += 2) {
              const bf16x8_t c0 = qA0, c1 = qA1;
              if (sl + 2 < 8) { R2_LOADS(srA, src, 256, sl + 2); qA0 = *(const bf16x8_t*)(qg + 32 * (sl + 2)); qA1 = *(const bf16x8_t*)(qg + 32 * (sl + 2) + 16); }
              R2_SLICE(0, c0, c1);
              R2_STORES(srB, 1);
              __syncthreads();
              const bf16x8_t e0 = qB0, e1 = qB1;
              if (sl + 3 < 8) { R2_LOADS(srB, src, 256, sl + 3); qB0 = *(const bf16x8_t*)(qg + 32 * (sl + 3)); qB1 = *(const bf16x8_t*)(qg + 32 * (sl + 3) + 16); }
              R2_SLICE(1, e0, e1);
              if (sl + 2 < 8) R2_STORES(srA, 0);
              __syncthreads();
          } }
        { R2_IDS const float qdec = __builtin_amdgcn_exp2f((float)(32 * nt + r + 1 + odd * 128) * lg2);
#pragma unroll
          for (int et = 0; et < 8; ++et)
#pragma unroll
              for (int i = 0; i < 16; ++i) acc[et][i] *= qdec; }
        const int nmt = odd ? 4 + nt + 1 : nt + 1;
        for (int mt = eh; mt < nmt; mt += 2) {
            R2_IDS const bf16* qg = R2_QG;
            f32x16 p;
#pragma unroll
            for (int i = 0; i < 16; ++i) p[i] = 0.f;
            const bf16* kb = K + ((size_t)(bh * SEQ + tk0 + 32 * mt + r)) * 256 + 8 * hh;
#pragma unroll 8
            for (int ks = 0; ks < 16; ++ks) p = MFMA32(*(const bf16x8_t*)(kb + ks * 16), *(const bf16x8_t*)(qg + ks * 16), p);
            const int nq = tq0 + 32 * nt + r, mk = tk0 + 32 * mt + 4 * hh;
#pragma unroll
            for (int i4 = 0; i4 < 4; ++i4) { float v[4];
#pragma unroll
                for (int k = 0; k < 4; ++k) { const int dist = nq - (mk + 8 * i4 + k); v[k] = dist < 0 ? 0.f : p[4 * i4 + k] * __builtin_amdgcn_exp2f((float)dist * lg2); }
                v2u wv; wv.x = cvtpk(v[0], v[1]); wv.y = cvtpk(v[2], v[3]);
                *(LAS v2u*)(lds + ((32 * nt + r) * R2_STR + 32 * mt + 8 * i4 + 4 * hh) * 2) = wv; }
        }
        { R2_IDS const bf16* src = VT + ((size_t)(bh * 512)) * SEQ + tk0; const LAS unsigned char* pb = lds + ((32 * nt + r) * R2_STR + 8 * hh) * 2;
          const int nsl = odd ? 8 : 4;
          R2_LOADS(srA, src, SEQ, 0); R2_LOADS(srB, src, SEQ, 1); R2_STORES(srA, 0);
          __syncthreads();
          for (int sl = 0; sl < nsl; sl += 2) {
              if (sl + 2 < nsl) R2_LOADS(srA, src, SEQ, sl + 2);
              if (sl < nmt) { const bf16x8_t bp0 = *(const LAS bf16x8_t*)(pb + sl * 64), bp1 = *(const LAS bf16x8_t*)(pb + sl * 64 + 32); R2_SLICE(0, bp0, bp1); }
              R2_STORES(srB, 1);
              __syncthreads();
              if (sl + 3 < nsl) R2_LOADS(srB, src, SEQ, sl + 3);
              if (sl + 1 < nmt) { const bf16x8_t bp0 = *(const LAS bf16x8_t*)(pb + (sl + 1) * 64), bp1 = *(const LAS bf16x8_t*)(pb + (sl + 1) * 64 + 32); R2_SLICE(1, bp0, bp1); }
              if (sl + 2 < nsl) R2_STORES(srA, 0);
              __syncthreads();
          } }
#undef R2_LOADS
#undef R2_STORES
#undef R2_AFRAG
#undef R2_SLICE
#undef R2_SB
#undef R2_QG
        { R2_IDS float ssq = 0.f;
#pragma unroll
          for (int et = 0; et < 8; ++et)
#pragma unroll
              for (int i = 0; i < 16; ++i) ssq += acc[et][i] * acc[et][i];
          ssq += __shfl_xor(ssq, 32);
          if (hh == 0) ssp[eh * 128 + 32 * nt + r] = ssq; }
        __syncthreads();
        { R2_IDS const float rstd = 1.0f / sqrtf((ssp[32 * nt + r] + ssp[128 + 32 * nt + r]) * (1.0f / 512.0f) + RMS_EPS);
          bf16* gp = GY + ((size_t)((bh >> 2) * SEQ + tq0 + 32 * nt + r)) * 2048 + h * 512 + 256 * eh + 4 * hh;
#pragma unroll
          for (int et = 0; et < 8; ++et)
#pragma unroll
              for (int i4 = 0; i4 < 4; ++i4) { bf16* p4 = gp + 32 * et + 8 * i4; const v2u gg = *(const v2u*)p4;
                  v2u wv; wv.x = cvtpk(acc[et][4 * i4] * rstd * __uint_as_float(gg.x << 16), acc[et][4 * i4 + 1] * rstd * __uint_as_float(gg.x & 0xffff0000u));
                  wv.y = cvtpk(acc[et][4 * i4 + 2] * rstd * __uint_as_float(gg.y << 16), acc[et][4 * i4 + 3] * rstd * __uint_as_float(gg.y & 0xffff0000u));
                  if (!dry || rstd == 1.2345e38f) *(v2u*)p4 = wv; if (i4 == 3 && (et & 1)) asm volatile("" ::: "memory"); } }
    }
}

__device__ __forceinline__ void ret_out_mfma_d(const int dry, const int tid, const int bid, LAS unsigned char* lds, const bf16* Q, const bf16* K, const bf16* VT, bf16* GY, const bf16* ST) { ret_out_mfma(tid, bid, lds, Q, K, VT, GY, ST, dry); }
#define XB_TMO      128
#define XB_XCNT(j)  (256  + 64 * (j))
#define XB_XSUB(j)  (1280 + 64 * (j))
#define XB_XGEN(j)  (2304 + 64 * (j))
#define XB_TOP      3328
#define XB_TOPGEN   3392
#define XCD_BAR_WORDS 3456
#define XB_SPIN_CAP (1u << 18)

__device__ __forceinline__ unsigned xb_ld(unsigned* p)              { return __hip_atomic_load(p, __ATOMIC_RELAXED, __HIP_MEMORY_SCOPE_AGENT); }
__device__ __forceinline__ unsigned xb_add(unsigned* p, unsigned v) { return __hip_atomic_fetch_add(p, v, __ATOMIC_RELAXED, __HIP_MEMORY_SCOPE_AGENT); }
__device__ __forceinline__ unsigned xb_xcc_id() { return (unsigned)__builtin_amdgcn_s_getreg((3 << 11) | 20) & 0xFu; }
#define XB_SPIN(cond, bar) do { unsigned _sp = 0; while (cond) { __builtin_amdgcn_s_sleep(1); \
    if ((++_sp & 255u) == 0u) { if (xb_ld(&(bar)[XB_TMO])) break; if (_sp > XB_SPIN_CAP) { atomicAdd(&(bar)[XB_TMO], 1u); break; } } } } while (0)

struct XcdBarrier {
    unsigned* bar; unsigned x;
    volatile LAS unsigned* st;
};

__device__ __forceinline__ XcdBarrier xcd_barrier_post(unsigned* bar, volatile LAS unsigned* st) {
    XcdBarrier b; b.bar = bar; b.x = xb_xcc_id(); b.st = st;
    if (threadIdx.x == 0) (void)xb_add(&bar[XB_XCNT(b.x)], 1u);
    return b;
}
__device__ __forceinline__ void xcd_barrier_complete(unsigned* bar, unsigned x, unsigned& nloc, unsigned& nx) {
    const unsigned G = gridDim.x * gridDim.y * gridDim.z;
    unsigned sum, cnt, mine, sp = 0u;
    for (;;) {
        sum = 0u; cnt = 0u; mine = 0u;
#pragma unroll
        for (unsigned j = 0; j < 16; ++j) { const unsigned c = xb_ld(&bar[XB_XCNT(j)]); sum += c; cnt += (c > 0u) ? 1u : 0u; mine = (j == x) ? c : mine; }
        if (sum == G) break;
        __builtin_amdgcn_s_sleep(1);
        if ((++sp & 255u) == 0u) { if (xb_ld(&bar[XB_TMO])) break; if (sp > XB_SPIN_CAP) { atomicAdd(&bar[XB_TMO], 1u); break; } }
    }
    nloc = mine > 0u ? mine : 1u; nx = cnt > 0u ? cnt : 1u;
}

__device__ __forceinline__ void xcd_barrier(const XcdBarrier& b) {
    asm volatile("s_waitcnt vmcnt(0)" ::: "memory");
    __syncthreads();
    if (threadIdx.x == 0) {
        unsigned* bar = b.bar;
        __builtin_amdgcn_s_waitcnt(0);
        unsigned nloc = b.st[0], nx = b.st[1];
        if (nloc == 0u) { xcd_barrier_complete(bar, b.x, nloc, nx); b.st[0] = nloc; b.st[1] = nx; }
        const unsigned old = xb_add(&bar[XB_XSUB(b.x)], 1u);
        const unsigned gen = old / nloc;
        if (old + 1u == (gen + 1u) * nloc) {
            __builtin_amdgcn_fence(__ATOMIC_RELEASE, "agent");
            asm volatile("s_waitcnt vmcnt(0)" ::: "memory");
            const unsigned og = xb_add(&bar[XB_TOP], 1u);
            const unsigned tg = og / nx;
            if (og + 1u == (tg + 1u) * nx) xb_add(&bar[XB_TOPGEN], 1u);
            else XB_SPIN(xb_ld(&bar[XB_TOPGEN]) == tg, bar);
            __builtin_amdgcn_fence(__ATOMIC_ACQUIRE, "agent");
            xb_add(&bar[XB_XGEN(b.x)], 1u);
            asm volatile("s_waitcnt vmcnt(0)" ::: "memory");
        } else {
            XB_SPIN(xb_ld(&bar[XB_XGEN(b.x)]) == gen, bar);
            __builtin_amdgcn_fence(__ATOMIC_ACQUIRE, "agent");
            asm volatile("s_waitcnt vmcnt(0)" ::: "memory");
        }
    }
    __syncthreads();
}


#if NAIVE_MIXERS
#define MIXER_RET_A
#define MIXER_RET_B
#define MIXER_DIFF
#else
#define MIXER_RET_A for (int rep_ = 0; rep_ < ((PROBE_DUP & 2) ? 2 : 1); ++rep_) if (IN(pb + 1)) { PH_BEGIN ret_scan_mfma(tid, bid, lds, (const bf16*)(ws + WS_K), (const bf16*)(ws + WS_VT), (bf16*)(ws + WS_ST)); }
#define MIXER_RET_B for (int rep_ = ((PROBE_DUP & 128) ? 1 : 0); rep_ >= 0; --rep_) if (IN(pb + 2)) { PH_BEGIN ret_out_mfma_d(rep_, tid, bid, lds, (const bf16*)(ws + WS_Q), (const bf16*)(ws + WS_K), (const bf16*)(ws + WS_VT), (bf16*)(ws + WS_G), (const bf16*)(ws + WS_ST)); }
#ifndef PROBE_AMODE
#define PROBE_AMODE 0
#endif
#define MIXER_DIFF for (int rep_ = 0; rep_ < ((PROBE_DUP & 1) ? 2 : 1); ++rep_) if (IN(pb + 2)) { PH_BEGIN const float* tab_ = (const float*)(ws + WS_TAB); \
    if (PROBE_AMODE != 0 && rep_ == 0) attn_mfma<PROBE_AMODE>(tid, bid, lds, (const bf16*)(ws + WS_Q), (const bf16*)(ws + WS_K), (const bf16*)(ws + WS_VT), (bf16*)(ws + WS_G), tab_, ka_in(ka, 8), tab_[1024 + j], ka_in(ka, 7) + j * 128, tab_[1024 + 2 + j]); else \
    attn_mfma(tid, bid, lds, (const bf16*)(ws + WS_Q), (const bf16*)(ws + WS_K), (const bf16*)(ws + WS_VT), (bf16*)(ws + WS_G), tab_, ka_in(ka, 8), tab_[1024 + j], ka_in(ka, 7) + j * 128, tab_[1024 + 2 + j]); }
#endif
#if NAIVE_MIXERS
__global__ void __launch_bounds__(NTHR) k_scan_naive(const bf16* K, const bf16* VT, bf16* ST) { ret_scan_naive(K, VT, ST); }
__global__ void __launch_bounds__(NTHR) k_rout_naive(const bf16* Q, const bf16* K, const bf16* VT, bf16* GY, const bf16* ST) {
    extern __shared__ __attribute__((aligned(16))) unsigned char lds_raw[]; ret_out_naive((LAS unsigned char*)lds_raw, Q, K, VT, GY, ST); }
__global__ void __launch_bounds__(NTHR, 2) k_scan_mfma(const bf16* K, const bf16* VT, bf16* ST) {
    extern __shared__ __attribute__((aligned(16))) unsigned char lds_raw[]; ret_scan_mfma(threadIdx.x, blockIdx.x, (LAS unsigned char*)lds_raw, K, VT, ST); }
__global__ void __launch_bounds__(NTHR, 2) k_rout_mfma(const bf16* Q, const bf16* K, const bf16* VT, bf16* GY, const bf16* ST) {
    extern __shared__ __attribute__((aligned(16))) unsigned char lds_raw[]; ret_out_mfma(threadIdx.x, blockIdx.x, (LAS unsigned char*)lds_raw, Q, K, VT, GY, ST); }
__global__ void __launch_bounds__(NTHR, 2) k_attn_mfma(const bf16* Qd, const bf16* Kd, const bf16* VTd, bf16* Od, const float* tab, int j, const float* subln, const float* rel_tab) {
    extern __shared__ __attribute__((aligned(16))) unsigned char lds_raw[]; attn_mfma(threadIdx.x, blockIdx.x, (LAS unsigned char*)lds_raw, Qd, Kd, VTd, Od, tab, rel_tab, tab[1024 + j], subln + j * 128, tab[1024 + 2 + j]); }
__global__ void __launch_bounds__(NTHR) k_attn_naive(const bf16* Qd, const bf16* Kd, const bf16* VTd, bf16* Od, const float* tab, int j, const float* subln) {
    extern __shared__ __attribute__((aligned(16))) unsigned char lds_raw[]; attn_naive((LAS unsigned char*)lds_raw, Qd, Kd, VTd, Od, tab, tab[1024 + j], subln + j * 128, tab[1024 + 2 + j]); }

#endif
typedef const unsigned char __attribute__((address_space(4)))* kaptr;
__device__ __forceinline__ kaptr ka_get() { kaptr p = (kaptr)__builtin_amdgcn_kernarg_segment_ptr(); asm volatile("" : "+s"(p)); return p; }
__device__ __forceinline__ const float* ka_in(kaptr p, int i) { return *(const float* const __attribute__((address_space(4)))*)(p + 8 * i); }
__device__ __forceinline__ float* ka_out(kaptr p) { return *(float* const __attribute__((address_space(4)))*)(p + 96); }
__device__ __forceinline__ unsigned char* ka_ws(kaptr p) { return *(unsigned char* const __attribute__((address_space(4)))*)(p + 104); }
__device__ __forceinline__ int tid_get() { int t = threadIdx.x; asm volatile("" : "+v"(t)); return t; }
__device__ __forceinline__ int bid_get() { int t = blockIdx.x; asm volatile("" : "+s"(t)); return t; }
#define PH_BEGIN const kaptr ka = ka_get(); unsigned char* const ws = ka_ws(ka); const int tid = tid_get(), lane = tid & 63, wave = __builtin_amdgcn_readfirstlane(tid >> 6); \
    const int bid = bid_get(); const int G = gridDim.x, gw = bid * NWAVES + wave, ngw = G * NWAVES; (void)bid; LAS float* const scr = (LAS float*)(lds + wave * 16384); (void)lane; (void)gw; (void)ngw; (void)scr; (void)ws;

__global__ void __launch_bounds__(NTHR, 2) fwd_mega(Args args_unused, int ph_lo, int ph_hi) {
    extern __shared__ __attribute__((aligned(16))) unsigned char lds_raw[];
    cg::grid_group grid = cg::this_grid();
    LAS unsigned char* lds = (LAS unsigned char*)lds_raw;
    volatile LAS unsigned* xst = (volatile LAS unsigned*)(lds + LDS_BYTES - 64);
    if (threadIdx.x < 2) xst[threadIdx.x] = 0u;
    __syncthreads();
    const XcdBarrier xbar = xcd_barrier_post((unsigned*)(ka_ws(ka_get()) + WS_CTL) + CW_BAR, xst);

#define IN(k) (ph_lo <= (k) && (k) < ph_hi)
#define SEAM(k) do { if (IN(k) && IN((k) + 1)) { if (ph_hi < 0) grid.sync(); else xcd_barrier(xbar); } } while (0)
    if (IN(0)) {
        PH_BEGIN
        conv_plain(ka_in(ka, 2), D, RET_IN, (bf16*)(ws + WS_WIN), scr, gw, ngw, lane);
        conv_plain(ka_in(ka, 3), 2048, D, (bf16*)(ws + WS_WOUT), scr, gw, ngw, lane);
        conv_gu(ka_in(ka, 9), ka_in(ka, 10), (bf16*)(ws + WS_WGU), scr, gw, ngw, lane);
        conv_plain(ka_in(ka, 11), FF, D, (bf16*)(ws + WS_WDN), scr, gw, ngw, lane);
        { const float* x = ka_in(ka, 0); const float* gains = ka_in(ka, 1); bf16* XN = (bf16*)(ws + WS_XN);
          for (int m = gw; m < M; m += ngw) rms_row_to_bf16(x + (size_t)m * D, gains, XN + (size_t)m * D, lane); }
        { unsigned* ctl = (unsigned*)(ws + WS_CTL); for (int i = bid * NTHR + tid; i < 16 * 64 * 64; i += G * NTHR) ctl[CW_CNT + i] = 0u; }
        if (bid == 0) {
            const float* rel_tab = ka_in(ka, 8); const float* diff_lambda = ka_in(ka, 6); float* lut = (float*)(ws + WS_TAB); float* lamtab = (float*)(ws + WS_TAB + 4096);
            for (int t = tid; t < 1024; t += NTHR) { const int h = t >> 7, n = t & 127; int bk;
                if (n < 16) bk = n; else { bk = 16 + (int)(__builtin_logf((float)n * (1.0f / 16.0f)) / 2.0794415416798357f * 16.0f); if (bk > 31) bk = 31; }
                lut[t] = rel_tab[bk * 8 + h] * LOG2E; }
            if (tid < 2) { const float* lm = diff_lambda + tid * 256; float a = 0.f, b2 = 0.f; for (int i = 0; i < 64; ++i) { a += lm[i] * lm[64 + i]; b2 += lm[128 + i] * lm[192 + i]; }
                const int li = 2 * tid + 1; const float linit = 0.8f - 0.6f * __builtin_expf(-0.3f * (float)li); lamtab[tid] = __builtin_expf(a) - __builtin_expf(b2) + linit; lamtab[2 + tid] = 1.0f - linit; }
        }
    }
    SEAM(0);

    for (int L = 0; L < DEPTH; ++L) {
        asm volatile("" : "+s"(L));
        const int j = L >> 1; const bool isRet = (L & 1) == 0; const int pb = 1 + 6 * L; (void)j;
        if (L > 0 && IN(pb)) { PH_BEGIN conv_plain(ka_in(ka, 11) + (size_t)L * FF * D, FF, D, (bf16*)(ws + WS_WDN), scr, gw, ngw, lane); __syncthreads(); }
        if (isRet) {
            for (int rep_ = 0; rep_ < ((PROBE_DUP & 4) ? 2 : 1); ++rep_) if (IN(pb)) { PH_BEGIN
              pg8::Gemm g{(const bf16*)(ws + WS_XN), (const bf16*)(ws + WS_WIN), M, RET_IN, D}; pg8::StaticOrder S; S.init(M, RET_IN, G, bid);
              pg8::EpiRetIn E{(bf16*)(ws + WS_Q), (bf16*)(ws + WS_K), (bf16*)(ws + WS_VT), (bf16*)(ws + WS_G), lds + 131072 + wave * 1536};
              pg8::gemm_phase<pg8::EpiRetIn, pg8::StaticOrder, true, true>(lds, g, S, E); }
            SEAM(pb);
            MIXER_RET_A
            SEAM(pb + 1);
            MIXER_RET_B
            SEAM(pb + 2);
        } else {
            if (IN(pb)) { PH_BEGIN
              pg8::Gemm g{(const bf16*)(ws + WS_XN), (const bf16*)(ws + WS_WIN), M, DIFF_IN, D}; pg8::StaticOrder S; S.init(M, DIFF_IN, G, bid);
              pg8::EpiDiffIn E{(bf16*)(ws + WS_Q), (bf16*)(ws + WS_K), (bf16*)(ws + WS_VT), 0.125f * LOG2E, lds + 131072 + wave * 1536};
              pg8::gemm_phase<pg8::EpiDiffIn, pg8::StaticOrder, true, true>(lds, g, S, E); }
            SEAM(pb);
            SEAM(pb + 1);
            MIXER_DIFF
            SEAM(pb + 2);
        }
        if (IN(pb + 3)) { PH_BEGIN
          const float* gL = ka_in(ka, 1) + (size_t)L * 4 * D; float* out = ka_out(ka); unsigned* ctl = (unsigned*)(ws + WS_CTL);
          pg8::Gemm g{(const bf16*)(ws + WS_G), (const bf16*)(ws + WS_WOUT), M, D, isRet ? 2048 : 1024}; pg8::StaticOrder S; S.init(M, D, G, bid);
          pg8::EpiNormResNorm E{L == 0 ? ka_in(ka, 0) : (const float*)out, out, (bf16*)(ws + WS_XN), gL + D, gL + 2 * D, (float*)(ws + WS_X), ctl + CW_CNT + (L * 4 + 0) * 64 * 64, RMS_EPS, 0};
          pg8::gemm_phase<pg8::EpiNormResNorm, pg8::StaticOrder, false, true>(lds, g, S, E); }
        SEAM(pb + 3);
        for (int rep_ = 0; rep_ < ((PROBE_DUP & 8) ? 2 : 1); ++rep_) if (IN(pb + 4)) { PH_BEGIN
          pg8::Gemm g{(const bf16*)(ws + WS_XN), (const bf16*)(ws + WS_WGU), M, 2 * FF, D}; pg8::StaticOrder S; S.init(M, 2 * FF, G, bid);
          pg8::EpiSwiGLU E{(bf16*)(ws + WS_ACT)};
          pg8::gemm_phase<pg8::EpiSwiGLU, pg8::StaticOrder, true, true>(lds, g, S, E); }
        SEAM(pb + 4);
        if (L + 1 < DEPTH && IN(pb + 5)) { PH_BEGIN
            const int nj = (L + 1) >> 1;
            if ((L + 1) & 1) { conv_plain(ka_in(ka, 4) + (size_t)nj * D * DIFF_IN, D, DIFF_IN, (bf16*)(ws + WS_WIN), scr, gw, ngw, lane); conv_plain(ka_in(ka, 5) + (size_t)nj * D * D, D, D, (bf16*)(ws + WS_WOUT), scr, gw, ngw, lane); }
            else { conv_plain(ka_in(ka, 2) + (size_t)nj * D * RET_IN, D, RET_IN, (bf16*)(ws + WS_WIN), scr, gw, ngw, lane); conv_plain(ka_in(ka, 3) + (size_t)nj * 2048 * D, 2048, D, (bf16*)(ws + WS_WOUT), scr, gw, ngw, lane); }
            conv_gu(ka_in(ka, 9) + (size_t)(L + 1) * D * FF, ka_in(ka, 10) + (size_t)(L + 1) * D * FF, (bf16*)(ws + WS_WGU), scr, gw, ngw, lane);
            __syncthreads();
        }
#if (PROBE_DUP & 32)
        if (IN(pb + 5)) { PH_BEGIN
          pg8::Gemm g{(const bf16*)(ws + WS_ACT), (const bf16*)(ws + WS_WDN), M, D, FF}; pg8::StaticOrder S; S.init(M, D, G, bid);
          pg8::EpiNull E{(float*)(ws + WS_TAB + 8192)};
          pg8::gemm_phase<pg8::EpiNull, pg8::StaticOrder, false, true>(lds, g, S, E); }
#endif
        if (IN(pb + 5)) { PH_BEGIN
          const float* gains = ka_in(ka, 1); const float* gL = gains + (size_t)L * 4 * D; float* out = ka_out(ka); unsigned* ctl = (unsigned*)(ws + WS_CTL);
          pg8::Gemm g{(const bf16*)(ws + WS_ACT), (const bf16*)(ws + WS_WDN), M, D, FF}; pg8::StaticOrder S; S.init(M, D, G, bid);
          const float* gnext = (L + 1 < DEPTH) ? gains + (size_t)(L + 1) * 4 * D : gL;
          pg8::EpiNormResNorm E{(const float*)out, out, (bf16*)(ws + WS_XN), gL + 3 * D, gnext, (float*)(ws + WS_X), ctl + CW_CNT + (L * 4 + 2) * 64 * 64, RMS_EPS, 0};
          pg8::gemm_phase<pg8::EpiNormResNorm, pg8::StaticOrder, false, true>(lds, g, S, E); }
        SEAM(pb + 5);
    }
}

extern "C" void kernel_launch(void* const* d_in, const int* in_sizes, int n_in, void* d_out, int out_size, void* d_ws, size_t ws_size, hipStream_t stream) {
    static int ready = 0;
    if (ready == 0) {
        ready = 1;
        if (n_in != 12 || out_size != M * D || ws_size < WS_END) { fprintf(stderr, "kernel_launch: unexpected problem (n_in %d, out %d, ws %zu)\n", n_in, out_size, ws_size); ready = -1; }
        else if (hipFuncSetAttribute((const void*)fwd_mega, hipFuncAttributeMaxDynamicSharedMemorySize, LDS_BYTES) != hipSuccess) { fprintf(stderr, "kernel_launch: hipFuncSetAttribute failed\n"); ready = -1; }
        else {
            int dev = 0, cus = 0, per_cu = 0; (void)hipGetDevice(&dev); (void)hipDeviceGetAttribute(&cus, hipDeviceAttributeMultiprocessorCount, dev);
            (void)hipOccupancyMaxActiveBlocksPerMultiprocessor(&per_cu, (const void*)fwd_mega, NTHR, LDS_BYTES);
            if (cus * per_cu < GRID) { fprintf(stderr, "kernel_launch: %d CUs x %d blocks may not hold the %d-workgroup cooperative grid (advisory; the cooperative launch itself decides)\n", cus, per_cu, GRID); }
            (void)hipGetLastError();
        }
    }
    if (ready < 0) return;
    (void)hipMemsetAsync((char*)d_ws + WS_CTL, 0, CTL_ZERO_BYTES, stream);
    Args a{};
    for (int i = 0; i < 12; ++i) a.in[i] = (const float*)d_in[i];
    a.out = (float*)d_out; a.ws = (unsigned char*)d_ws;
    unsigned char* ws = (unsigned char*)d_ws;
    auto mega = [&](int lo, int hi) {
        int plo = lo, phi = hi; void* kargs[] = {&a, &plo, &phi};
        const hipError_t e = hipLaunchCooperativeKernel((const void*)fwd_mega, dim3(GRID), dim3(NTHR), kargs, LDS_BYTES, stream);
        if (e != hipSuccess) fprintf(stderr, "kernel_launch: cooperative launch failed: %s\n", hipGetErrorString(e));
    };
#if NAIVE_MIXERS
    int lo = 0;
    for (int L = 0; L < DEPTH; ++L) {
        const int pb = 1 + 6 * L;
#if PER_PHASE_LAUNCH
        for (int k = lo; k < pb + 1; ++k) mega(k, k + 1);
#else
        mega(lo, pb + 1);
#endif
        if ((L & 1) == 0) {
#if MFMA_SCAN
            hipLaunchKernelGGL(k_scan_mfma, dim3(GRID), dim3(NTHR), 140000, stream, (const bf16*)(ws + WS_K), (const bf16*)(ws + WS_VT), (bf16*)(ws + WS_ST));
#else
            hipLaunchKernelGGL(k_scan_naive, dim3(GRID), dim3(NTHR), 0, stream, (const bf16*)(ws + WS_K), (const bf16*)(ws + WS_VT), (bf16*)(ws + WS_ST));
#endif
            hipLaunchKernelGGL(MFMA_ROUT ? k_rout_mfma : k_rout_naive, dim3(GRID), dim3(NTHR), 140000, stream, (const bf16*)(ws + WS_Q), (const bf16*)(ws + WS_K), (const bf16*)(ws + WS_VT), (bf16*)(ws + WS_G), (const bf16*)(ws + WS_ST));
        } else {
#if MFMA_ATTN
            hipLaunchKernelGGL(k_attn_mfma, dim3(GRID), dim3(NTHR), 73728, stream, (const bf16*)(ws + WS_Q), (const bf16*)(ws + WS_K), (const bf16*)(ws + WS_VT), (bf16*)(ws + WS_G), (const float*)(ws + WS_TAB), L >> 1, (const float*)d_in[7], (const float*)d_in[8]);
#else
            hipLaunchKernelGGL(k_attn_naive, dim3(GRID), dim3(NTHR), 32768, stream, (const bf16*)(ws + WS_Q), (const bf16*)(ws + WS_K), (const bf16*)(ws + WS_VT), (bf16*)(ws + WS_G), (const float*)(ws + WS_TAB), L >> 1, (const float*)d_in[7]);
#endif
        }
        lo = pb + 3;
#ifdef TRUNC_PHASE
        if (TRUNC_PHASE < pb + 6 + 1) { for (int k = lo; k <= TRUNC_PHASE; ++k) mega(k, k + 1); return; }
#endif
    }
#if PER_PHASE_LAUNCH
    for (int k = lo; k < 1 + 6 * DEPTH; ++k) mega(k, k + 1);
#else
    mega(lo, 1 + 6 * DEPTH);
#endif
#else
    mega(0, 1 + 6 * DEPTH);
#endif
}
```

Baseline: 3.865 ms.

## Replace LDS-transposed V stores with scalar scatters and simplify retention pipelining

The V-transpose epilogues in the retention and diff input projections no longer stage through an LDS patch. Each element is now written directly to global memory as a scalar bf16 store with a stride of SEQ. The retention chunk-state loops lose their double register-staged prefetch (srA/srB) and go back to a single-slice prefetch, and the QK unroll drops from 8 to 4. The change also removes the ATT_LOCKSTEP path, hoists the g2 gain loads in the norm epilogue, and clamps the LUT index for negative distances. The uncoalesced 2-byte scatter and the shallower prefetch are likely to cost memory efficiency and latency hiding, in exchange for lower register and LDS pressure.

Result: faster. 3.788 ms (-2.0%).

```diff
diff --git a/kernel.hip b/kernel.hip
--- a/kernel.hip
+++ b/kernel.hip
@@ -45,18 +45,9 @@
     s = __builtin_amdgcn_sinf(fr); c = __builtin_amdgcn_cosf(fr);
 }
 constexpr int SEQ_ = 8192;
-__device__ __forceinline__ void store_tr16x32(PG8_LAS unsigned char* patch, const f32x4& v0, const f32x4& v1, bf16_t* dst, size_t colstride, int fr, int fq, int lane) {
-    PG8_LAS bf16_t* w = (PG8_LAS bf16_t*)(patch + (8 * fq) * 48) + fr;
-#pragma unroll
-    for (int i = 0; i < 4; ++i) { w[(i) * 24] = f2bf1(v0[i]); w[(4 + i) * 24] = f2bf1(v1[i]); }
-    asm volatile("s_waitcnt lgkmcnt(0)" ::: "memory");
-    const u32x4 t = *(const PG8_LAS u32x4*)(patch + (lane >> 1) * 48 + (lane & 1) * 16);
-    *(u32x4*)(dst + (size_t)(lane >> 1) * colstride + (lane & 1) * 8) = t;
-    asm volatile("s_waitcnt lgkmcnt(0)" ::: "memory");
-}
 struct EpiRetIn {
     static constexpr bool PERM = true, AFTER_DRAIN = false;
-    bf16_t *Q, *K, *VT, *G; PG8_LAS unsigned char* patch;
+    bf16_t *Q, *K, *VT, *G;
     __device__ __forceinline__ void operator()(const f32x4 (&acc)[2][2][4][2], const Unit& u, int wr, int wc, int fr, int fq) const {
         const int pn = u.pn, jb = wc * 32 + 8 * fq, rowb = u.pm * BM + wr * 64 + fr;
         if (pn < 8) {
@@ -79,14 +70,18 @@
                     *(u32x4*)p = pack8(o1[0], o1[1]); *(u32x4*)(p + 128) = pack8(o2[0], o2[1]);
                 }
         } else if (pn < 16) {
-            const int h = (pn - 8) >> 1, eb0 = ((pn - 8) & 1) * 256 + wc * 32, lane = fr + 16 * fq;
+            const int h = (pn - 8) >> 1, eb = ((pn - 8) & 1) * 256 + jb;
 #pragma unroll
             for (int ai = 0; ai < 2; ++ai)
 #pragma unroll
                 for (int m = 0; m < 4; ++m) {
-                    int row0 = u.pm * BM + wr * 64 + ai * HALF + m * 16; asm volatile("" : "+s"(row0)); const int b = row0 >> 13, s0 = row0 & (SEQ_ - 1);
-#pragma unroll
-                    for (int bj = 0; bj < 2; ++bj) store_tr16x32(patch, acc[ai][bj][m][0], acc[ai][bj][m][1], VT + ((size_t)((b * 4 + h) * 512 + eb0 + 128 * bj)) * SEQ_ + s0, SEQ_, fr, fq, lane);
+                    const int row = rowb + ai * HALF + m * 16, b = row >> 13, s = row & (SEQ_ - 1);
+#pragma unroll
+                    for (int bj = 0; bj < 2; ++bj)
+#pragma unroll
+                        for (int n = 0; n < 2; ++n)
+#pragma unroll
+                            for (int i = 0; i < 4; ++i) { const int e = eb + 128 * bj + 4 * n + i; VT[((size_t)((b * 4 + h) * 512 + e)) * SEQ_ + s] = f2bf1(acc[ai][bj][m][n][i]); }
                 }
         } else {
             const int cb = (pn - 16) * 256 + jb;
@@ -103,7 +98,7 @@
 };
 struct EpiDiffIn {
     static constexpr bool PERM = true, AFTER_DRAIN = false;
-    bf16_t *Q, *K, *VT; float qscale; PG8_LAS unsigned char* patch;
+    bf16_t *Q, *K, *VT; float qscale;
     __device__ __forceinline__ void operator()(const f32x4 (&acc)[2][2][4][2], const Unit& u, int wr, int wc, int fr, int fq) const {
         const int pn = u.pn, jb = wc * 32 + 8 * fq, rowb = u.pm * BM + wr * 64 + fr;
         if (pn < 8) {
@@ -117,15 +112,17 @@
                     for (int bj = 0; bj < 2; ++bj) *(u32x4*)(dst + (size_t)row * 1024 + cb + 128 * bj) = pack8(acc[ai][bj][m][0] * sc, acc[ai][bj][m][1] * sc);
                 }
         } else {
-            const int lane = fr + 16 * fq;
 #pragma unroll
             for (int ai = 0; ai < 2; ++ai)
 #pragma unroll
                 for (int m = 0; m < 4; ++m) {
-                    int row0 = u.pm * BM + wr * 64 + ai * HALF + m * 16; asm volatile("" : "+s"(row0)); const int b = row0 >> 13, s0 = row0 & (SEQ_ - 1);
+                    const int row = rowb + ai * HALF + m * 16, b = row >> 13, s = row & (SEQ_ - 1);
 #pragma unroll
                     for (int bj = 0; bj < 2; ++bj) { const int h = (pn - 8) * 2 + bj;
-                        store_tr16x32(patch, acc[ai][bj][m][0], acc[ai][bj][m][1], VT + ((size_t)((b * 8 + h) * 128 + wc * 32)) * SEQ_ + s0, SEQ_, fr, fq, lane); }
+#pragma unroll
+                        for (int n = 0; n < 2; ++n)
+#pragma unroll
+                            for (int i = 0; i < 4; ++i) { const int e = jb + 4 * n + i; VT[((size_t)((b * 8 + h) * 128 + e)) * SEQ_ + s] = f2bf1(acc[ai][bj][m][n][i]); } }
                 }
         }
     }
@@ -203,10 +200,15 @@
                 for (int t = 0; t < 4; ++t) v += __hip_atomic_load(slot + (size_t)c * 16384 * 4 + t, __ATOMIC_RELAXED, __HIP_MEMORY_SCOPE_AGENT);
                 q[c] = v; }
             const float r1 = 1.0f / sqrtf(q[0] * (1.0f / 1024.0f) + eps);
-            const float ss2 = q[1] + (r1 + r1) * q[2] + r1 * r1 * q[3];
+            const float ss2 = q[1] + 2.0f * r1 * q[2] + r1 * r1 * q[3];
             S[row] = (f32x2v){r1, 1.0f / sqrtf(fmaxf(ss2, 0.f) * (1.0f / 1024.0f) + eps)};
         }
         asm volatile("s_waitcnt lgkmcnt(0)" ::: "memory"); __builtin_amdgcn_s_barrier(); asm volatile("" ::: "memory");
+        f32x4 g2v[2][2];
+#pragma unroll
+        for (int bj = 0; bj < 2; ++bj)
+#pragma unroll
+            for (int n = 0; n < 2; ++n) g2v[bj][n] = *(const f32x4*)(g2 + col0 + bj * HALF + n * 16);
 #pragma unroll
         for (int ai = 0; ai < 2; ++ai)
 #pragma unroll
@@ -215,7 +217,7 @@
                 for (int bj = 0; bj < 2; ++bj)
 #pragma unroll
                     for (int n = 0; n < 2; ++n) { const f32x4 bs = *(const f32x4*)(base + off + bj * HALF + n * 16); const f32x4 x1 = bs + acc[ai][bj][m][n] * sr.x * gv[bj][n];
-                        const f32x4 o = x1 * sr.y * *(const f32x4*)(g2 + col0 + bj * HALF + n * 16); u32x2 w; w.x = cvt_pk_bf16(o[0], o[1]); w.y = cvt_pk_bf16(o[2], o[3]);
+                        const f32x4 o = x1 * sr.y * g2v[bj][n]; u32x2 w; w.x = cvt_pk_bf16(o[0], o[1]); w.y = cvt_pk_bf16(o[2], o[3]);
                         if (!dry || x1[0] == 1.2345e38f) { *(f32x4*)(out + off + bj * HALF + n * 16) = x1; *(u32x2*)(xn + off + bj * HALF + n * 16) = w; } }
                 if (m & 1) asm volatile("" ::: "memory"); }
     }
@@ -356,9 +358,6 @@
 #undef PG8_SCHED
 }
 }
-#ifndef ATT_LOCKSTEP
-#define ATT_LOCKSTEP 0
-#endif
 #ifndef PROBE_DUP
 #define PROBE_DUP 0
 #endif
@@ -620,7 +619,8 @@
 #define AT_SOFTMAX(t) do { const int k0 = (t) * 64; \
         if (qw - k0 - 63 < 113) { \
             _Pragma("unroll") for (int i = 0; i < 16; ++i) { const int rel0 = qabs - (k0 + crow(i, hh)), rel1 = rel0 - 32; \
-                p0[i] = rel0 < 0 ? NEG : p0[i] + lut[rel0 > 127 ? 127 : rel0]; p1[i] = rel1 < 0 ? NEG : p1[i] + lut[rel1 > 127 ? 127 : rel1]; } } \
+                const float b0_ = lut[rel0 < 0 ? 0 : (rel0 > 127 ? 127 : rel0)], b1_ = lut[rel1 < 0 ? 0 : (rel1 > 127 ? 127 : rel1)];     \
+                p0[i] = rel0 < 0 ? NEG : p0[i] + b0_; p1[i] = rel1 < 0 ? NEG : p1[i] + b1_; } } \
         float mt = max3f(p0[0], p0[1], p1[0]), mu = max3f(p0[2], p0[3], p1[1]); mt = max3f(mt, p1[2], p1[3]); \
         _Pragma("unroll") for (int i = 4; i < 16; i += 4) { mt = max3f(mt, p0[i], p0[i + 1]); mu = max3f(mu, p0[i + 2], p0[i + 3]); mt = max3f(mt, p1[i], p1[i + 1]); mu = max3f(mu, p1[i + 2], p1[i + 3]); } \
         mt = xhalf_max(fmaxf(mt, mu)) - mref; \
@@ -634,21 +634,6 @@
               p0[i] = a.x; p0[i + 1] = a.y; p1[i] = b.x; p1[i + 1] = b.y; ls2 += a; ls2 += b; } \
           l += ls2.x + ls2.y; } \
         pb0 = pack_frag(p0, 0); pb1 = pack_frag(p0, 1); pb2 = pack_frag(p1, 0); pb3 = pack_frag(p1, 1); } while (0)
-#if ATT_LOCKSTEP
-        __syncthreads();
-        AT_LOADK(0); AT_LOADV(0); AT_STOREK(0); AT_STOREV(0);
-        __syncthreads();
-        for (int t = 0; t < NT; ++t) {
-            f32x16 p0, p1; bf16x8_t pb0, pb1, pb2, pb3;
-#pragma unroll
-            for (int i = 0; i < 16; ++i) { p0[i] = 0.f; p1[i] = 0.f; }
-            if (t + 1 < NT) { AT_LOADK(t + 1); AT_LOADV(t + 1); }
-            if (t < NTw) { AT_QKB(t & 1); AT_SOFTMAX(t); AT_PVB(t & 1); }
-            if (t + 1 < NT) { AT_STOREK((t + 1) & 1); AT_STOREV((t + 1) & 1); }
-            __syncthreads();
-        }
-        (void)isY;
-#else
         __syncthreads();
         AT_LOADK(0); AT_LOADV(0); AT_STOREK(0); AT_STOREV(0); AT_LOADK(1); AT_STOREK(1);
         __syncthreads();
@@ -669,7 +654,6 @@
         }
         __syncthreads();
         if (!isY) __syncthreads();
-#endif
 #undef AT_LOADK
 #undef AT_LOADV
 #undef AT_STOREK
@@ -763,30 +747,22 @@
         for (int et = 0; et < 8; ++et)
 #pragma unroll
             for (int i = 0; i < 16; ++i) acc[et][i] = 0.f;
-        v4u srA[4], srB[4];
+        v4u sr[4];
 #define R2_QG (Q + ((size_t)(bh * SEQ + tq0 + 32 * nt + r)) * 256 + 8 * hh)
-#define R2_LOADS(sr, src, rstride, sl) do { _Pragma("unroll") for (int i = 0; i < 4; ++i) sr[i] = *(const v4u*)((src) + (size_t)(srow + 128 * i) * (rstride) + 32 * (sl) + 8 * sc4); } while (0)
-#define R2_STORES(sr, bf) do { _Pragma("unroll") for (int i = 0; i < 4; ++i) *(LAS v4u*)(lds + (bf) * R2_SBUF + sso + 128 * i * 64) = sr[i]; } while (0)
+#define R2_LOADS(src, rstride, sl) do { _Pragma("unroll") for (int i = 0; i < 4; ++i) sr[i] = *(const v4u*)((src) + (size_t)(srow + 128 * i) * (rstride) + 32 * (sl) + 8 * sc4); } while (0)
+#define R2_STORES(bf) do { _Pragma("unroll") for (int i = 0; i < 4; ++i) *(LAS v4u*)(lds + (bf) * R2_SBUF + sso + 128 * i * 64) = sr[i]; } while (0)
 #define R2_AFRAG(bf, et, ksl) (*(const LAS bf16x8_t*)(lds + (bf) * R2_SBUF + fro + (et) * 32 * 64 + (((2 * (ksl) + hh) ^ fsw) * 16)))
 #define R2_SB __builtin_amdgcn_sched_barrier(0)
 #define R2_SLICE(bf, b0, b1) do { const int bf_ = (bf); const bf16x8_t b0_ = (b0), b1_ = (b1); bf16x8_t fa0, fb0, fa1, fb1, fa2, fb2; { fa0 = R2_AFRAG(bf_, 0, 0); fb0 = R2_AFRAG(bf_, 0, 1); } R2_SB; { fa1 = R2_AFRAG(bf_, 1, 0); fb1 = R2_AFRAG(bf_, 1, 1); } R2_SB; { fa2 = R2_AFRAG(bf_, 2, 0); fb2 = R2_AFRAG(bf_, 2, 1); } R2_SB; { acc[0] = MFMA32(fa0, b0_, acc[0]); acc[0] = MFMA32(fb0, b1_, acc[0]); } R2_SB; { fa0 = R2_AFRAG(bf_, 3, 0); fb0 = R2_AFRAG(bf_, 3, 1); } R2_SB; { acc[1] = MFMA32(fa1, b0_, acc[1]); acc[1] = MFMA32(fb1, b1_, acc[1]); } R2_SB; { fa1 = R2_AFRAG(bf_, 4, 0); fb1 = R2_AFRAG(bf_, 4, 1); } R2_SB; { acc[2] = MFMA32(fa2, b0_, acc[2]); acc[2] = MFMA32(fb2, b1_, acc[2]); } R2_SB; { fa2 = R2_AFRAG(bf_, 5, 0); fb2 = R2_AFRAG(bf_, 5, 1); } R2_SB; { acc[3] = MFMA32(fa0, b0_, acc[3]); acc[3] = MFMA32(fb0, b1_, acc[3]); } R2_SB; { fa0 = R2_AFRAG(bf_, 6, 0); fb0 = R2_AFRAG(bf_, 6, 1); } R2_SB; { acc[4] = MFMA32(fa1, b0_, acc[4]); acc[4] = MFMA32(fb1, b1_, acc[4]); } R2_SB; { fa1 = R2_AFRAG(bf_, 7, 0); fb1 = R2_AFRAG(bf_, 7, 1); } R2_SB; { acc[5] = MFMA32(fa2, b0_, acc[5]); acc[5] = MFMA32(fb2, b1_, acc[5]); } R2_SB; { acc[6] = MFMA32(fa0, b0_, acc[6]); acc[6] = MFMA32(fb0, b1_, acc[6]); } R2_SB; { acc[7] = MFMA32(fa1, b0_, acc[7]); acc[7] = MFMA32(fb1, b1_, acc[7]); } R2_SB; } while (0)
         { R2_IDS const bf16* qg = R2_QG; const bf16* src = ST + (((size_t)(bh * 32 + (c >> 1))) * 512) * 256;
           __syncthreads();
-          bf16x8_t qA0, qA1, qB0, qB1;
-          R2_LOADS(srA, src, 256, 0); qA0 = *(const bf16x8_t*)(qg); qA1 = *(const bf16x8_t*)(qg + 16);
-          R2_LOADS(srB, src, 256, 1); qB0 = *(const bf16x8_t*)(qg + 32); qB1 = *(const bf16x8_t*)(qg + 48);
-          R2_STORES(srA, 0);
+          R2_LOADS(src, 256, 0); R2_STORES(0);
           __syncthreads();
-          for (int sl = 0; sl < 8; sl += 2) {
-              const bf16x8_t c0 = qA0, c1 = qA1;
-              if (sl + 2 < 8) { R2_LOADS(srA, src, 256, sl + 2); qA0 = *(const bf16x8_t*)(qg + 32 * (sl + 2)); qA1 = *(const bf16x8_t*)(qg + 32 * (sl + 2) + 16); }
-              R2_SLICE(0, c0, c1);
-              R2_STORES(srB, 1);
-              __syncthreads();
-              const bf16x8_t e0 = qB0, e1 = qB1;
-              if (sl + 3 < 8) { R2_LOADS(srB, src, 256, sl + 3); qB0 = *(const bf16x8_t*)(qg + 32 * (sl + 3)); qB1 = *(const bf16x8_t*)(qg + 32 * (sl + 3) + 16); }
-              R2_SLICE(1, e0, e1);
-              if (sl + 2 < 8) R2_STORES(srA, 0);
+          for (int sl = 0; sl < 8; ++sl) {
+              if (sl + 1 < 8) R2_LOADS(src, 256, sl + 1);
+              const bf16x8_t bq0 = *(const bf16x8_t*)(qg + 32 * sl), bq1 = *(const bf16x8_t*)(qg + 32 * sl + 16);
+              R2_SLICE(sl & 1, bq0, bq1);
+              if (sl + 1 < 8) R2_STORES((sl + 1) & 1);
               __syncthreads();
           } }
         { R2_IDS const float qdec = __builtin_amdgcn_exp2f((float)(32 * nt + r + 1 + odd * 128) * lg2);
@@ -801,7 +777,7 @@
 #pragma unroll
             for (int i = 0; i < 16; ++i) p[i] = 0.f;
             const bf16* kb = K + ((size_t)(bh * SEQ + tk0 + 32 * mt + r)) * 256 + 8 * hh;
-#pragma unroll 8
+#pragma unroll 4
             for (int ks = 0; ks < 16; ++ks) p = MFMA32(*(const bf16x8_t*)(kb + ks * 16), *(const bf16x8_t*)(qg + ks * 16), p);
             const int nq = tq0 + 32 * nt + r, mk = tk0 + 32 * mt + 4 * hh;
 #pragma unroll
@@ -813,16 +789,15 @@
         }
         { R2_IDS const bf16* src = VT + ((size_t)(bh * 512)) * SEQ + tk0; const LAS unsigned char* pb = lds + ((32 * nt + r) * R2_STR + 8 * hh) * 2;
           const int nsl = odd ? 8 : 4;
-          R2_LOADS(srA, src, SEQ, 0); R2_LOADS(srB, src, SEQ, 1); R2_STORES(srA, 0);
+          R2_LOADS(src, SEQ, 0); R2_STORES(0);
           __syncthreads();
-          for (int sl = 0; sl < nsl; sl += 2) {
-              if (sl + 2 < nsl) R2_LOADS(srA, src, SEQ, sl + 2);
-              if (sl < nmt) { const bf16x8_t bp0 = *(const LAS bf16x8_t*)(pb + sl * 64), bp1 = *(const LAS bf16x8_t*)(pb + sl * 64 + 32); R2_SLICE(0, bp0, bp1); }
-              R2_STORES(srB, 1);
-              __syncthreads();
-              if (sl + 3 < nsl) R2_LOADS(srB, src, SEQ, sl + 3);
-              if (sl + 1 < nmt) { const bf16x8_t bp0 = *(const LAS bf16x8_t*)(pb + (sl + 1) * 64), bp1 = *(const LAS bf16x8_t*)(pb + (sl + 1) * 64 + 32); R2_SLICE(1, bp0, bp1); }
-              if (sl + 2 < nsl) R2_STORES(srA, 0);
+          for (int sl = 0; sl < nsl; ++sl) {
+              if (sl + 1 < nsl) R2_LOADS(src, SEQ, sl + 1);
+              if (sl < nmt) {
+                  const bf16x8_t bp0 = *(const LAS bf16x8_t*)(pb + sl * 64), bp1 = *(const LAS bf16x8_t*)(pb + sl * 64 + 32);
+                  R2_SLICE(sl & 1, bp0, bp1);
+              }
+              if (sl + 1 < nsl) R2_STORES((sl + 1) & 1);
               __syncthreads();
           } }
 #undef R2_LOADS
@@ -997,7 +972,7 @@
         if (isRet) {
             for (int rep_ = 0; rep_ < ((PROBE_DUP & 4) ? 2 : 1); ++rep_) if (IN(pb)) { PH_BEGIN
               pg8::Gemm g{(const bf16*)(ws + WS_XN), (const bf16*)(ws + WS_WIN), M, RET_IN, D}; pg8::StaticOrder S; S.init(M, RET_IN, G, bid);
-              pg8::EpiRetIn E{(bf16*)(ws + WS_Q), (bf16*)(ws + WS_K), (bf16*)(ws + WS_VT), (bf16*)(ws + WS_G), lds + 131072 + wave * 1536};
+              pg8::EpiRetIn E{(bf16*)(ws + WS_Q), (bf16*)(ws + WS_K), (bf16*)(ws + WS_VT), (bf16*)(ws + WS_G)};
               pg8::gemm_phase<pg8::EpiRetIn, pg8::StaticOrder, true, true>(lds, g, S, E); }
             SEAM(pb);
             MIXER_RET_A
@@ -1007,7 +982,7 @@
         } else {
             if (IN(pb)) { PH_BEGIN
               pg8::Gemm g{(const bf16*)(ws + WS_XN), (const bf16*)(ws + WS_WIN), M, DIFF_IN, D}; pg8::StaticOrder S; S.init(M, DIFF_IN, G, bid);
-              pg8::EpiDiffIn E{(bf16*)(ws + WS_Q), (bf16*)(ws + WS_K), (bf16*)(ws + WS_VT), 0.125f * LOG2E, lds + 131072 + wave * 1536};
+              pg8::EpiDiffIn E{(bf16*)(ws + WS_Q), (bf16*)(ws + WS_K), (bf16*)(ws + WS_VT), 0.125f * LOG2E};
               pg8::gemm_phase<pg8::EpiDiffIn, pg8::StaticOrder, true, true>(lds, g, S, E); }
             SEAM(pb);
             SEAM(pb + 1);
```
